# Kernel tuning notes

Hardware: AMD Instinct MI355X
Metric: run time of the kernel (lower is better)

The kernel has to match this reference:

```python
"""One inference step of a hybrid diffusion / flow-matching backbone (4 interleaved layers).

Layer i uses token mixer (i mod 4). The mixers are 0 = multi-scale pooling, 1 = grouped-query attention
with QK-norm and 2-D axial rotary positions, 2 = differential attention, and 3 = windowed GQA
(+-128 tokens) with a learned per-head sink logit. Every layer is followed by a gated ConvFFN.
Every sub-layer is pre-RMSNorm plus adaLN modulation (shift, scale, gate) from SiLU(cond). Context
tokens use the learned vector c_ctx as cond, and latent tokens use the per-request c.

Context tokens form an un-noised prefix of the same trunk. They read only context tokens. Latent
tokens attend in one softmax to their latent keys (all of them, or their band) plus all context keys.
Pooling and the FFN convolution treat context and latent as separate sequences.

Inputs:
  x_prompt      (BATCH, SEQ, D_MODEL)          context tokens of group (i)
  x_sample      (DEC_BATCH, DEC_SEQ, D_MODEL)  noisy latent tokens of group (ii), grid width GRID_W
  cache_gqa_k / cache_gqa_v  (DEC_BATCH, N_GQA, PAST_LEN, N_KV, HEAD_DIM)
  cache_diff_k  (DEC_BATCH, N_DIFF, PAST_LEN, DIFF_HEADS, 2, HEAD_DIM)
  cache_diff_v  (DEC_BATCH, N_DIFF, PAST_LEN, DIFF_HEADS, 2*HEAD_DIM)
  cache_win_k / cache_win_v  (DEC_BATCH, N_WIN, PAST_LEN, N_KV, HEAD_DIM)
  c             (DEC_BATCH, D_MODEL)  conditioning of the denoising requests
  c_ctx         (D_MODEL,)            learned conditioning vector of context tokens
  followed by the weights.
Output tuple (y_prompt, y_sample, gqa_k, gqa_v, diff_k, diff_v, win_k, win_v):
  y_prompt (BATCH, SEQ, D_MODEL), y_sample (DEC_BATCH, DEC_SEQ, D_MODEL).
  The remaining six arrays are the context keys/values of group (i), with leading dim BATCH and
  PAST_LEN replaced by SEQ, in the same layouts as the cache_* inputs.
"""
import math
import jax, jax.numpy as jnp
from jax import lax

D_MODEL = 1024
BATCH = 16
SEQ = 256
DEPTH = 4
DEC_BATCH = 2
DEC_SEQ = 1024
PAST_LEN = 256

GRID_W = 64
N_MIXERS = 4
HEAD_DIM = 64
N_HEADS = D_MODEL // HEAD_DIM
N_KV = N_HEADS // 4
GQA_GROUP = N_HEADS // N_KV
DIFF_HEADS = D_MODEL // (2 * HEAD_DIM)
POOL_WINDOWS = (2, 4, 8, 16)
POOL_GROUPS = len(POOL_WINDOWS)
POOL_CH = D_MODEL // POOL_GROUPS
WINDOW = 128
Q_BLOCK = 128
D_FF = ((8 * D_MODEL // 3 + 127) // 128) * 128
CONV_W = 3
ROPE_THETA = 10000.0
EPS = 1e-6
NEG = -1e30
N_POOL = (DEPTH + 3) // 4
N_GQA = (DEPTH + 2) // 4
N_DIFF = (DEPTH + 1) // 4
N_WIN = DEPTH // 4


F32 = jnp.float32


def rmsnorm(x, g):
    xf = x.astype(F32)
    y = xf * lax.rsqrt(jnp.mean(xf * xf, axis=-1, keepdims=True) + EPS)
    return (y * g.astype(F32)).astype(x.dtype)


def modulation(cvec, w_mod, b_mod):
    m = jax.nn.silu(cvec) @ w_mod + b_mod
    return jnp.split(m, 6, axis=-1)


def modulate(h, shift, scale):
    return h * (1 + scale) + shift


def rope_tables(S):
    rows = S // GRID_W
    row = jnp.repeat(jnp.arange(rows), GRID_W).astype(F32)
    col = jnp.tile(jnp.arange(GRID_W), rows).astype(F32)
    half = HEAD_DIM // 2
    inv = ROPE_THETA ** (-jnp.arange(0, half, 2, dtype=F32) / half)
    ang = jnp.stack([row[:, None] * inv, col[:, None] * inv], axis=1)
    return jnp.cos(ang), jnp.sin(ang)


def apply_rope(x, cos, sin):
    shp = x.shape
    xa = x.astype(F32).reshape(shp[:-1] + (2, 2, HEAD_DIM // 4))
    x1, x2 = xa[..., 0, :], xa[..., 1, :]
    bshape = (shp[1],) + (1,) * (x.ndim - 3) + (2, HEAD_DIM // 4)
    cs, sn = cos.reshape(bshape), sin.reshape(bshape)
    out = jnp.stack([x1 * cs - x2 * sn, x2 * cs + x1 * sn], axis=-2)
    return out.reshape(shp).astype(x.dtype)


def pool_mix(h, w_pool, scale):
    B, S, D = h.shape
    hf = h.astype(F32)
    cs = jnp.concatenate([jnp.zeros((B, 1, D), F32), jnp.cumsum(hf, axis=1)], axis=1)
    t = jnp.arange(S)
    outs = []
    for g, w in enumerate(POOL_WINDOWS):
        lo = jnp.clip(t - w // 2, 0, S)
        hi = jnp.clip(t - w // 2 + w, 0, S)
        sl = slice(g * POOL_CH, (g + 1) * POOL_CH)
        csg = cs[:, :, sl]
        cnt = (hi - lo).astype(F32)[None, :, None]
        pooled = (csg[:, hi] - csg[:, lo]) / cnt - hf[:, :, sl]
        outs.append(pooled.astype(h.dtype) @ w_pool[g])
    return jnp.concatenate(outs, axis=-1) * scale


def conv_ffn(h, w_in, conv_w, conv_b, w_out):
    u = h @ w_in
    up = jnp.pad(u, ((0, 0), (1, 1), (0, 0)))
    uc = up[:, :-2] * conv_w[0] + up[:, 1:-1] * conv_w[1] + up[:, 2:] * conv_w[2] + conv_b
    a, b = jnp.split(uc, 2, axis=-1)
    return (jax.nn.silu(a) * b) @ w_out


def gqa_proj(h, w_qkv, qn, kn):
    B, S, _ = h.shape
    qkv = h @ w_qkv
    nq, nk = N_HEADS * HEAD_DIM, N_KV * HEAD_DIM
    q = qkv[..., :nq].reshape(B, S, N_HEADS, HEAD_DIM)
    k = qkv[..., nq:nq + nk].reshape(B, S, N_KV, HEAD_DIM)
    v = qkv[..., nq + nk:].reshape(B, S, N_KV, HEAD_DIM)
    return rmsnorm(q, qn), rmsnorm(k, kn), v


def gqa_attend(q, k, v, sink=None):
    B, S, H, Dh = q.shape
    nb = S // Q_BLOCK
    qb = q.reshape(B, nb, Q_BLOCK, N_KV, GQA_GROUP, Dh).transpose(1, 0, 2, 3, 4, 5)
    scale = Dh ** -0.5

    def one(qblk):
        s = jnp.einsum('bqkgd,blkd->bkgql', qblk, k).astype(F32) * scale
        if sink is not None:
            col = jnp.broadcast_to(sink.astype(F32).reshape(1, N_KV, GQA_GROUP, 1, 1), s.shape[:-1] + (1,))
            p = jax.nn.softmax(jnp.concatenate([s, col], axis=-1), axis=-1)[..., :-1]
        else:
            p = jax.nn.softmax(s, axis=-1)
        return jnp.einsum('bkgql,blkd->bqkgd', p.astype(v.dtype), v)

    o = lax.map(one, qb)
    return o.transpose(1, 0, 2, 3, 4, 5).reshape(B, S, H * Dh)


def window_attend(q, k_lat, v_lat, k_ctx, v_ctx, sink):
    B, S, H, Dh = q.shape
    nb = S // Q_BLOCK
    scale = Dh ** -0.5

    def band(a):
        ap = jnp.pad(a, ((0, 0), (WINDOW, WINDOW), (0, 0), (0, 0)))
        ab = ap.reshape(B, nb + 2, Q_BLOCK, N_KV, Dh)
        return jnp.concatenate([ab[:, :-2], ab[:, 1:-1], ab[:, 2:]], axis=2)

    kw, vw = band(k_lat), band(v_lat)
    qb = q.reshape(B, nb, Q_BLOCK, N_KV, GQA_GROUP, Dh)
    s_loc = jnp.einsum('bnqkgd,bnlkd->bnkgql', qb, kw).astype(F32) * scale
    s_ctx = jnp.einsum('bnqkgd,blkd->bnkgql', qb, k_ctx).astype(F32) * scale
    qi = jnp.arange(Q_BLOCK)[:, None]
    kj = jnp.arange(3 * Q_BLOCK)[None, :]
    kpos = jnp.arange(nb)[:, None, None] * Q_BLOCK - Q_BLOCK + kj
    valid = (jnp.abs(kj - Q_BLOCK - qi) <= WINDOW)[None] & (kpos >= 0) & (kpos < S)
    s_loc = jnp.where(valid[None, :, None, None], s_loc, NEG)
    col = jnp.broadcast_to(sink.astype(F32).reshape(1, 1, N_KV, GQA_GROUP, 1, 1), s_loc.shape[:-1] + (1,))
    p = jax.nn.softmax(jnp.concatenate([s_loc, s_ctx, col], axis=-1), axis=-1)
    nl = 3 * Q_BLOCK
    p_loc = p[..., :nl].astype(v_lat.dtype)
    p_ctx = p[..., nl:-1].astype(v_lat.dtype)
    o = jnp.einsum('bnkgql,bnlkd->bnqkgd', p_loc, vw) + jnp.einsum('bnkgql,blkd->bnqkgd', p_ctx, v_ctx)
    return o.reshape(B, S, H * Dh)


def diff_proj(h, w_qkv, qn, kn):
    B, S, _ = h.shape
    qkv = h @ w_qkv
    q = qkv[..., :D_MODEL].reshape(B, S, DIFF_HEADS, 2, HEAD_DIM)
    k = qkv[..., D_MODEL:2 * D_MODEL].reshape(B, S, DIFF_HEADS, 2, HEAD_DIM)
    v = qkv[..., 2 * D_MODEL:].reshape(B, S, DIFF_HEADS, 2 * HEAD_DIM)
    return rmsnorm(q, qn), rmsnorm(k, kn), v


def diff_attend(q, k, v, lam):
    B, S, H, _, Dh = q.shape
    nb = S // Q_BLOCK
    qb = q.reshape(B, nb, Q_BLOCK, H, 2, Dh).transpose(1, 0, 2, 3, 4, 5)
    scale = Dh ** -0.5

    def one(qblk):
        s = jnp.einsum('bqhcd,blhcd->bhcql', qblk, k).astype(F32) * scale
        p = jax.nn.softmax(s, axis=-1)
        pd = p[:, :, 0] - lam * p[:, :, 1]
        return jnp.einsum('bhql,blhe->bqhe', pd.astype(v.dtype), v)

    o = lax.map(one, qb)
    return o.transpose(1, 0, 2, 3, 4).reshape(B, S, H, 2 * Dh)


def diff_lambda(lq1, lk1, lq2, lk2, lambda_init):
    return (jnp.exp(jnp.sum(lq1.astype(F32) * lk1.astype(F32)))
            - jnp.exp(jnp.sum(lq2.astype(F32) * lk2.astype(F32))) + lambda_init)


def diff_out(o, sub_g, lambda_init, w_o):
    B, S = o.shape[:2]
    o = rmsnorm(o, sub_g) * (1.0 - lambda_init)
    return o.reshape(B, S, D_MODEL) @ w_o


def setup_inputs(seed: int = 0) -> dict:
    key = jax.random.key(seed)
    ks = iter(jax.random.split(key, 64))
    nrm = lambda shape, s=1.0: jax.random.normal(next(ks), shape, F32) * s
    D, F = D_MODEL, D_FF
    return {
        "x_prompt": nrm((BATCH, SEQ, D)),
        "x_sample": nrm((DEC_BATCH, DEC_SEQ, D)),
        "cache_gqa_k": nrm((DEC_BATCH, N_GQA, PAST_LEN, N_KV, HEAD_DIM)),
        "cache_gqa_v": nrm((DEC_BATCH, N_GQA, PAST_LEN, N_KV, HEAD_DIM)),
        "cache_diff_k": nrm((DEC_BATCH, N_DIFF, PAST_LEN, DIFF_HEADS, 2, HEAD_DIM)),
        "cache_diff_v": nrm((DEC_BATCH, N_DIFF, PAST_LEN, DIFF_HEADS, 2 * HEAD_DIM)),
        "cache_win_k": nrm((DEC_BATCH, N_WIN, PAST_LEN, N_KV, HEAD_DIM)),
        "cache_win_v": nrm((DEC_BATCH, N_WIN, PAST_LEN, N_KV, HEAD_DIM)),
        "c": nrm((DEC_BATCH, D)),
        "c_ctx": nrm((D,)),
        "norm1_g": 1.0 + nrm((DEPTH, D), 0.05),
        "norm2_g": 1.0 + nrm((DEPTH, D), 0.05),
        "w_mod": nrm((DEPTH, D, 6 * D), 0.5 * D ** -0.5),
        "b_mod": nrm((DEPTH, 6 * D), 0.02),
        "ffn_w_in": nrm((DEPTH, D, 2 * F), D ** -0.5),
        "ffn_conv_w": nrm((DEPTH, CONV_W, 2 * F), CONV_W ** -0.5),
        "ffn_conv_b": nrm((DEPTH, 2 * F), 0.02),
        "ffn_w_out": nrm((DEPTH, F, D), F ** -0.5),
        "pool_w": nrm((N_POOL, POOL_GROUPS, POOL_CH, POOL_CH), POOL_CH ** -0.5),
        "pool_scale": 1.0 + nrm((N_POOL, D), 0.1),
        "gqa_w_qkv": nrm((N_GQA, D, (N_HEADS + 2 * N_KV) * HEAD_DIM), D ** -0.5),
        "gqa_q_norm": 1.0 + nrm((N_GQA, HEAD_DIM), 0.05),
        "gqa_k_norm": 1.0 + nrm((N_GQA, HEAD_DIM), 0.05),
        "gqa_w_o": nrm((N_GQA, N_HEADS * HEAD_DIM, D), (N_HEADS * HEAD_DIM) ** -0.5),
        "diff_w_qkv": nrm((N_DIFF, D, 3 * D), D ** -0.5),
        "diff_q_norm": 1.0 + nrm((N_DIFF, HEAD_DIM), 0.05),
        "diff_k_norm": 1.0 + nrm((N_DIFF, HEAD_DIM), 0.05),
        "diff_lambda_q1": nrm((N_DIFF, HEAD_DIM), 0.1),
        "diff_lambda_k1": nrm((N_DIFF, HEAD_DIM), 0.1),
        "diff_lambda_q2": nrm((N_DIFF, HEAD_DIM), 0.1),
        "diff_lambda_k2": nrm((N_DIFF, HEAD_DIM), 0.1),
        "diff_sub_norm": 1.0 + nrm((N_DIFF, 2 * HEAD_DIM), 0.05),
        "diff_w_o": nrm((N_DIFF, D, D), D ** -0.5),
        "win_w_qkv": nrm((N_WIN, D, (N_HEADS + 2 * N_KV) * HEAD_DIM), D ** -0.5),
        "win_q_norm": 1.0 + nrm((N_WIN, HEAD_DIM), 0.05),
        "win_k_norm": 1.0 + nrm((N_WIN, HEAD_DIM), 0.05),
        "win_sink": nrm((N_WIN, N_HEADS), 0.5),
        "win_w_o": nrm((N_WIN, N_HEADS * HEAD_DIM, D), (N_HEADS * HEAD_DIM) ** -0.5),
    }


def reference(x_prompt, x_sample, cache_gqa_k, cache_gqa_v, cache_diff_k, cache_diff_v,
              cache_win_k, cache_win_v, c, c_ctx, norm1_g, norm2_g, w_mod, b_mod,
              ffn_w_in, ffn_conv_w, ffn_conv_b, ffn_w_out, pool_w, pool_scale,
              gqa_w_qkv, gqa_q_norm, gqa_k_norm, gqa_w_o,
              diff_w_qkv, diff_q_norm, diff_k_norm, diff_lambda_q1, diff_lambda_k1,
              diff_lambda_q2, diff_lambda_k2, diff_sub_norm, diff_w_o,
              win_w_qkv, win_q_norm, win_k_norm, win_sink, win_w_o):
    xp, xs = x_prompt, x_sample
    cos, sin = rope_tables(xs.shape[1])
    gk, gv, dk, dv, wk, wv = [], [], [], [], [], []
    for i in range(DEPTH):
        m, j = i % N_MIXERS, i // N_MIXERS
        p_sh1, p_sc1, p_g1, p_sh2, p_sc2, p_g2 = modulation(c_ctx, w_mod[i], b_mod[i])
        s_sh1, s_sc1, s_g1, s_sh2, s_sc2, s_g2 = [t[:, None, :] for t in modulation(c, w_mod[i], b_mod[i])]
        hp = modulate(rmsnorm(xp, norm1_g[i]), p_sh1, p_sc1)
        hs = modulate(rmsnorm(xs, norm1_g[i]), s_sh1, s_sc1)
        if m == 0:
            op = pool_mix(hp, pool_w[j], pool_scale[j])
            os_ = pool_mix(hs, pool_w[j], pool_scale[j])
        elif m == 1:
            q, k, v = gqa_proj(hp, gqa_w_qkv[j], gqa_q_norm[j], gqa_k_norm[j])
            gk.append(k); gv.append(v)
            op = gqa_attend(q, k, v) @ gqa_w_o[j]
            q, k, v = gqa_proj(hs, gqa_w_qkv[j], gqa_q_norm[j], gqa_k_norm[j])
            q, k = apply_rope(q, cos, sin), apply_rope(k, cos, sin)
            k_all = jnp.concatenate([cache_gqa_k[:, j], k], axis=1)
            v_all = jnp.concatenate([cache_gqa_v[:, j], v], axis=1)
            os_ = gqa_attend(q, k_all, v_all) @ gqa_w_o[j]
        elif m == 2:
            lam_init = 0.8 - 0.6 * math.exp(-0.3 * i)
            lam = diff_lambda(diff_lambda_q1[j], diff_lambda_k1[j], diff_lambda_q2[j], diff_lambda_k2[j], lam_init)
            q, k, v = diff_proj(hp, diff_w_qkv[j], diff_q_norm[j], diff_k_norm[j])
            dk.append(k); dv.append(v)
            op = diff_out(diff_attend(q, k, v, lam), diff_sub_norm[j], lam_init, diff_w_o[j])
            q, k, v = diff_proj(hs, diff_w_qkv[j], diff_q_norm[j], diff_k_norm[j])
            q, k = apply_rope(q, cos, sin), apply_rope(k, cos, sin)
            k_all = jnp.concatenate([cache_diff_k[:, j], k], axis=1)
            v_all = jnp.concatenate([cache_diff_v[:, j], v], axis=1)
            os_ = diff_out(diff_attend(q, k_all, v_all, lam), diff_sub_norm[j], lam_init, diff_w_o[j])
        else:
            q, k, v = gqa_proj(hp, win_w_qkv[j], win_q_norm[j], win_k_norm[j])
            wk.append(k); wv.append(v)
            op = gqa_attend(q, k, v, win_sink[j]) @ win_w_o[j]
            q, k, v = gqa_proj(hs, win_w_qkv[j], win_q_norm[j], win_k_norm[j])
            q, k = apply_rope(q, cos, sin), apply_rope(k, cos, sin)
            os_ = window_attend(q, k, v, cache_win_k[:, j], cache_win_v[:, j], win_sink[j]) @ win_w_o[j]
        xp = xp + p_g1 * op
        xs = xs + s_g1 * os_
        hp = modulate(rmsnorm(xp, norm2_g[i]), p_sh2, p_sc2)
        hs = modulate(rmsnorm(xs, norm2_g[i]), s_sh2, s_sc2)
        xp = xp + p_g2 * conv_ffn(hp, ffn_w_in[i], ffn_conv_w[i], ffn_conv_b[i], ffn_w_out[i])
        xs = xs + s_g2 * conv_ffn(hs, ffn_w_in[i], ffn_conv_w[i], ffn_conv_b[i], ffn_w_out[i])
    new_gqa_k = jnp.stack(gk, axis=1)
    new_gqa_v = jnp.stack(gv, axis=1)
    new_diff_k = jnp.stack(dk, axis=1)
    new_diff_v = jnp.stack(dv, axis=1)
    new_win_k = jnp.stack(wk, axis=1)
    new_win_v = jnp.stack(wv, axis=1)
    return (xp, xs, new_gqa_k, new_gqa_v, new_diff_k, new_diff_v, new_win_k, new_win_v)
```

## Files before the change

kernel.hip:

```cpp
#ifndef HOST_EMU
#include <hip/hip_runtime.h>
#include <hip/hip_cooperative_groups.h>
#include <cstdio>
#include <cstdint>
#include <cmath>
namespace cg = cooperative_groups;
#endif

#ifndef CFG_BATCH
#define CFG_BATCH 16
#endif
#ifndef CFG_DFF
#define CFG_DFF 2816
#endif

namespace cfg {
constexpr int D = 1024, BATCH = CFG_BATCH, SEQ = 256, DEC_BATCH = 2, DEC_SEQ = 1024, PAST = 256;
constexpr int TCTX = BATCH * SEQ, TLAT = DEC_BATCH * DEC_SEQ, T = TCTX + TLAT;
constexpr int DFF = CFG_DFF, DFF2 = 2 * DFF;
constexpr int NCOND = 3, MODW = 6 * D;
constexpr float EPS = 1e-6f;
}
using namespace cfg;

typedef unsigned short bf16_t;
#ifdef HOST_EMU
static inline float bf2f(bf16_t v) { unsigned u = (unsigned)v << 16; float f; memcpy(&f, &u, 4); return f; }
static inline bf16_t f2bf(float f) { unsigned u; memcpy(&u, &f, 4); return (bf16_t)((u + 0x7fffu + ((u >> 16) & 1u)) >> 16); }
#else
__device__ __forceinline__ float bf2f(bf16_t v) { return __uint_as_float((unsigned)v << 16); }
__device__ __forceinline__ bf16_t f2bf(float f) { unsigned u = __float_as_uint(f); return (bf16_t)((u + 0x7fffu + ((u >> 16) & 1u)) >> 16); }
#endif

__device__ __forceinline__ int tok_cond(int t) { return t < TCTX ? 0 : 1 + (t - TCTX) / DEC_SEQ; }
__device__ __forceinline__ void tok_seq(int t, int& s0, int& L) {
  if (t < TCTX) { s0 = (t / SEQ) * SEQ; L = SEQ; } else { s0 = TCTX + ((t - TCTX) / DEC_SEQ) * DEC_SEQ; L = DEC_SEQ; }
}
__device__ __forceinline__ float silu_f(float x) { return x / (1.0f + expf(-x)); }

#ifdef HOST_EMU
static inline long opaque_tid() { return (long)blockIdx.x * blockDim.x + threadIdx.x; }
#else
__device__ __forceinline__ long opaque_tid() { int t = (int)(blockIdx.x * blockDim.x + threadIdx.x); asm volatile("" : "+v"(t)); return (long)t; }
#endif
#define GRID_STRIDE(idx, total) \
  for (long idx = opaque_tid(), _gs = (long)gridDim.x * blockDim.x; idx < (long)(total); idx += _gs)

__device__ void nk_copy_x(const float* xp, const float* xs, float* X) {
  GRID_STRIDE(i, (long)T * D) X[i] = i < (long)TCTX * D ? xp[i] : xs[i - (long)TCTX * D];
}

__device__ void nk_mod(const float* c, const float* c_ctx, const float* w_mod, const float* b_mod, float* MOD, int nlayer) {
  GRID_STRIDE(i, (long)nlayer * NCOND * MODW) {
    const int n = (int)(i % MODW), cd = (int)((i / MODW) % NCOND), l = (int)(i / ((long)MODW * NCOND));
    const float* cv = cd == 0 ? c_ctx : c + (cd - 1) * D;
    const float* w = w_mod + (long)l * D * MODW + n;
    float acc = 0.f;
    for (int k = 0; k < D; ++k) acc += silu_f(cv[k]) * w[(long)k * MODW];
    MOD[i] = acc + b_mod[(long)l * MODW + n];
  }
}

__device__ void nk_rope_table(float* ROPE) {
  GRID_STRIDE(i, (long)DEC_SEQ * 32) {
    const int pos = (int)(i / 32), a = (int)((i / 16) % 2), f = (int)(i % 16);
    const float inv = powf(10000.0f, -(float)(2 * f) / 32.0f), ang = (a == 0 ? (float)(pos / 64) : (float)(pos % 64)) * inv;
    ROPE[2 * i] = cosf(ang); ROPE[2 * i + 1] = sinf(ang);
  }
}

__device__ void nk_wt(const float* W, int K, int N, bf16_t* WT) {
  GRID_STRIDE(i, (long)K * N) { const int n = (int)(i / K), k = (int)(i % K); WT[i] = f2bf(W[(long)k * N + n]); }
}

__device__ void nk_rstd(const float* X, float* RSTD) {
  GRID_STRIDE(t, T) {
    const float* x = X + t * D; float ss = 0.f;
    for (int d = 0; d < D; ++d) ss += x[d] * x[d];
    RSTD[t] = 1.0f / sqrtf(ss / (float)D + EPS);
  }
}

__device__ void nk_normmod(const float* X, const float* RSTD, const float* g, const float* MODl, int sh_chunk, int sc_chunk, bf16_t* Hb) {
  GRID_STRIDE(i, (long)T * D) {
    const int t = (int)(i / D), d = (int)(i % D); const float* m = MODl + (long)tok_cond(t) * MODW;
    Hb[i] = f2bf(X[i] * RSTD[t] * g[d] * (1.0f + m[sc_chunk * D + d]) + m[sh_chunk * D + d]);
  }
}

__device__ void nk_gemm_bf(const bf16_t* A, int lda, const bf16_t* Bt, int ldb, bf16_t* C, int ldc, int M, int N, int K) {
  GRID_STRIDE(i, (long)M * N) {
    const int t = (int)(i / N), n = (int)(i % N); const bf16_t* a = A + (long)t * lda; const bf16_t* b = Bt + (long)n * ldb;
    float acc = 0.f;
    for (int k = 0; k < K; ++k) acc += bf2f(a[k]) * bf2f(b[k]);
    C[(long)t * ldc + n] = f2bf(acc);
  }
}

__device__ void nk_gemm_res(const bf16_t* A, int lda, int a_pn_step, const bf16_t* Bt, int ldb, float* X, int M, int N, int K,
                            const float* MODl, int gate_chunk, const float* colscale) {
  GRID_STRIDE(i, (long)M * N) {
    const int t = (int)(i / N), n = (int)(i % N); const bf16_t* a = A + (long)t * lda + (n / 256) * a_pn_step; const bf16_t* b = Bt + (long)n * ldb;
    float acc = 0.f;
    for (int k = 0; k < K; ++k) acc += bf2f(a[k]) * bf2f(b[k]);
    if (colscale) acc *= colscale[n];
    X[(long)t * D + n] += MODl[(long)tok_cond(t) * MODW + gate_chunk * D + n] * acc;
  }
}

__device__ void nk_pool(const bf16_t* Hb, bf16_t* PDb) {
  GRID_STRIDE(i, (long)T * D) {
    const int t = (int)(i / D), d = (int)(i % D), g = d / 256, w = 2 << g; int s0, L; tok_seq(t, s0, L);
    const int pos = t - s0; int lo = pos - w / 2, hi = pos - w / 2 + w; lo = lo < 0 ? 0 : lo; hi = hi > L ? L : hi;
    float s = 0.f;
    for (int j = lo; j < hi; ++j) s += bf2f(Hb[(long)(s0 + j) * D + d]);
    PDb[i] = f2bf(s / (float)(hi - lo) - bf2f(Hb[i]));
  }
}

__device__ void nk_qknorm_rope(bf16_t* QKV, int ld, int nq, int nk, int kcol0, const float* qn, const float* kn, float* kout) {
  GRID_STRIDE(i, (long)T * (nq + nk)) {
    const int t = (int)(i / (nq + nk)), s = (int)(i % (nq + nk));
    bf16_t* v = QKV + (long)t * ld + (s < nq ? s * 64 : kcol0 + (s - nq) * 64); const float* w = s < nq ? qn : kn;
    float ss = 0.f;
    for (int d = 0; d < 64; ++d) ss += bf2f(v[d]) * bf2f(v[d]);
    const float r = 1.0f / sqrtf(ss / 64.0f + EPS);
    if (t < TCTX) {
      for (int d = 0; d < 64; ++d) { const float y = bf2f(v[d]) * r * w[d]; v[d] = f2bf(y); if (s >= nq) kout[(long)t * (nk * 64) + (s - nq) * 64 + d] = y; }
    } else {
      const int pos = (t - TCTX) % DEC_SEQ; const float prow = (float)(pos / 64), pcol = (float)(pos % 64);
      for (int a = 0; a < 2; ++a)
        for (int f = 0; f < 16; ++f) {
          const float inv = powf(10000.0f, -(float)(2 * f) / 32.0f), ang = (a == 0 ? prow : pcol) * inv, cs = cosf(ang), sn = sinf(ang);
          const int i1 = a * 32 + f, i2 = a * 32 + 16 + f; const float x1 = bf2f(v[i1]) * r * w[i1], x2 = bf2f(v[i2]) * r * w[i2];
          v[i1] = f2bf(x1 * cs - x2 * sn); v[i2] = f2bf(x2 * cs + x1 * sn);
        }
    }
  }
}

__device__ void nk_copy_cols_f(const bf16_t* S, int ld, int col0, int width, int rows, float* out) {
  GRID_STRIDE(i, (long)rows * width) { const int t = (int)(i / width), j = (int)(i % width); out[i] = bf2f(S[(long)t * ld + col0 + j]); }
}

__device__ __forceinline__ float dot64_bb(const bf16_t* a, const bf16_t* b) {
  float s = 0.f;
  for (int d = 0; d < 64; ++d) s += bf2f(a[d]) * bf2f(b[d]);
  return s;
}
__device__ __forceinline__ float dot64_bf(const bf16_t* a, const float* b) {
  float s = 0.f;
  for (int d = 0; d < 64; ++d) s += bf2f(a[d]) * bf2f(f2bf(b[d]));
  return s;
}

template <int MODE>
__device__ void nk_attn(const bf16_t* QKV, int ld, int kcol0, int vcol0, const float* ck, const float* cv, int cld,
                        const float* sink, const float* lq1, const float* lk1, const float* lq2, const float* lk2, float lam_init, bf16_t* O) {
  GRID_STRIDE(i, (long)T * 64) {
    const int t = (int)(i / 64), r = (int)(i % 64); const bool lat = t >= TCTX; int s0, L; tok_seq(t, s0, L);
    const int b = lat ? (t - TCTX) / DEC_SEQ : 0, ncache = lat ? PAST : 0;
    int jlo = 0, jhi = L - 1;
    if (MODE == 1 && lat) { const int pos = t - s0; jlo = pos - 128 < 0 ? 0 : pos - 128; jhi = pos + 128 > L - 1 ? L - 1 : pos + 128; }
    if (MODE != 2) {
      const int h = r / 4, ch = r % 4, koff = (h / 4) * 64, voff = (h / 4) * 64 + ch * 16; const bf16_t* q = QKV + (long)t * ld + h * 64;
      float m = -3.0e38f;
      for (int p = 0; p < ncache; ++p) m = fmaxf(m, dot64_bf(q, ck + (long)(b * PAST + p) * cld + koff) * 0.125f);
      for (int j = jlo; j <= jhi; ++j) m = fmaxf(m, dot64_bb(q, QKV + (long)(s0 + j) * ld + kcol0 + koff) * 0.125f);
      if (MODE == 1) m = fmaxf(m, sink[h]);
      float sum = 0.f, o[16];
#pragma unroll
      for (int e = 0; e < 16; ++e) o[e] = 0.f;
      for (int p = 0; p < ncache; ++p) {
        const float pr = expf(dot64_bf(q, ck + (long)(b * PAST + p) * cld + koff) * 0.125f - m); sum += pr; const float* v = cv + (long)(b * PAST + p) * cld + voff;
#pragma unroll
        for (int e = 0; e < 16; ++e) o[e] += pr * v[e];
      }
      for (int j = jlo; j <= jhi; ++j) {
        const float pr = expf(dot64_bb(q, QKV + (long)(s0 + j) * ld + kcol0 + koff) * 0.125f - m); sum += pr; const bf16_t* v = QKV + (long)(s0 + j) * ld + vcol0 + voff;
#pragma unroll
        for (int e = 0; e < 16; ++e) o[e] += pr * bf2f(v[e]);
      }
      if (MODE == 1) sum += expf(sink[h] - m);
#pragma unroll
      for (int e = 0; e < 16; ++e) O[(long)t * D + h * 64 + ch * 16 + e] = f2bf(o[e] / sum);
    } else {
      float d1 = 0.f, d2 = 0.f;
      for (int d = 0; d < 64; ++d) { d1 += lq1[d] * lk1[d]; d2 += lq2[d] * lk2[d]; }
      const float lam = expf(d1) - expf(d2) + lam_init;
      const int hd = r / 8, ch = r % 8, voff = hd * 128 + ch * 16; float res[16];
#pragma unroll
      for (int e = 0; e < 16; ++e) res[e] = 0.f;
      for (int c = 0; c < 2; ++c) {
        const int koff = hd * 128 + c * 64; const bf16_t* q = QKV + (long)t * ld + koff;
        float m = -3.0e38f;
        for (int p = 0; p < ncache; ++p) m = fmaxf(m, dot64_bf(q, ck + (long)(b * PAST + p) * cld + koff) * 0.125f);
        for (int j = jlo; j <= jhi; ++j) m = fmaxf(m, dot64_bb(q, QKV + (long)(s0 + j) * ld + kcol0 + koff) * 0.125f);
        float sum = 0.f, o[16];
#pragma unroll
        for (int e = 0; e < 16; ++e) o[e] = 0.f;
        for (int p = 0; p < ncache; ++p) {
          const float pr = expf(dot64_bf(q, ck + (long)(b * PAST + p) * cld + koff) * 0.125f - m); sum += pr; const float* v = cv + (long)(b * PAST + p) * cld + voff;
#pragma unroll
          for (int e = 0; e < 16; ++e) o[e] += pr * v[e];
        }
        for (int j = jlo; j <= jhi; ++j) {
          const float pr = expf(dot64_bb(q, QKV + (long)(s0 + j) * ld + kcol0 + koff) * 0.125f - m); sum += pr; const bf16_t* v = QKV + (long)(s0 + j) * ld + vcol0 + voff;
#pragma unroll
          for (int e = 0; e < 16; ++e) o[e] += pr * bf2f(v[e]);
        }
        const float f = (c == 0 ? 1.0f : -lam) / sum;
#pragma unroll
        for (int e = 0; e < 16; ++e) res[e] += f * o[e];
      }
#pragma unroll
      for (int e = 0; e < 16; ++e) O[(long)t * D + voff + e] = f2bf(res[e]);
    }
  }
}

__device__ void nk_subnorm(bf16_t* O, const float* sub_g, float factor) {
  GRID_STRIDE(i, (long)T * 8) {
    bf16_t* o = O + i * 128; float ss = 0.f;
    for (int e = 0; e < 128; ++e) ss += bf2f(o[e]) * bf2f(o[e]);
    const float r = factor / sqrtf(ss / 128.0f + EPS);
    for (int e = 0; e < 128; ++e) o[e] = f2bf(bf2f(o[e]) * r * sub_g[e]);
  }
}

__device__ void nk_convgate(const bf16_t* U, const float* cw, const float* cb, bf16_t* G) {
  GRID_STRIDE(i, (long)T * DFF) {
    const int t = (int)(i / DFF), f = (int)(i % DFF); int s0, L; tok_seq(t, s0, L); const int pos = t - s0; float uc[2];
#pragma unroll
    for (int hf = 0; hf < 2; ++hf) {
      const int col = hf * DFF + f; const bf16_t* u = U + (long)t * DFF2 + col;
      float a = bf2f(u[0]) * cw[DFF2 + col] + cb[col];
      if (pos > 0) a += bf2f(u[-DFF2]) * cw[col];
      if (pos < L - 1) a += bf2f(u[DFF2]) * cw[2 * DFF2 + col];
      uc[hf] = a;
    }
    G[i] = f2bf(silu_f(uc[0]) * uc[1]);
  }
}

#ifndef HOST_EMU
#ifndef USE_ENGINE
#define USE_ENGINE 1
#endif
namespace pg8 {
#define PG8_LAS __attribute__((address_space(3)))
typedef unsigned short bf16_t;
typedef short bf16x8 __attribute__((ext_vector_type(8)));
typedef float f32x4 __attribute__((ext_vector_type(4)));
typedef unsigned u32x4 __attribute__((ext_vector_type(4)));
constexpr int BM = 256, BK = 64, HALF = 128, HTB = HALF * BK * 2  , STAGE_BYTES = 8 * HTB, NXCD = 8, WGM = 8;

__host__ __device__ __forceinline__ int lds_byte(int r, int c) { const int st = (r >> 4) * 2 + (c >> 5), rr = r & 15, cc = c & 31, ob = rr * 64 + cc * 2; return st * 1024 + (ob ^ (((ob >> 9) & 1) << 5)); }
__host__ __device__ __forceinline__ void stage_rc(int b, int& R, int& C) { const int st = b / 1024, sb = b % 1024, swz = sb ^ (((sb >> 9) & 1) << 5); R = (st >> 1) * 16 + swz / 64; C = (st & 1) * 32 + (swz % 64) / 2; }
__host__ __device__ __forceinline__ int perm32(int rho) { const int n = rho >> 4, i = rho & 15; return 8 * (i >> 2) + 4 * n + (i & 3); }

struct Unit { int pm, pn; };
struct Gemm { const bf16_t* A; const bf16_t* Bt; int M, N, K, lda, ldb, a_pn_step; };

struct StaticOrder {
    int nM, nN, nwg, G, c;
    __host__ __device__ void init(int M, int N, int G_, int c_) { nM = M / BM; nN = N / BM; nwg = nM * nN; G = G_; c = c_; }
    __host__ __device__ bool next(int i, Unit& u) const {
        const long L = (long)i * G + c; if (L >= nwg) return false;
        int wgid = (int)L; { const int q = nwg / NXCD, r = nwg % NXCD, xcd = wgid % NXCD, off = wgid / NXCD; wgid = (xcd < r ? xcd * (q + 1) : r * (q + 1) + (xcd - r) * q) + off; }
        const int nig = WGM * nN, gid = wgid / nig, fm = gid * WGM, gsz = (nM - fm) < WGM ? (nM - fm) : WGM;
        u.pm = fm + ((wgid % nig) % gsz); u.pn = (wgid % nig) / gsz; return true;
    }
    __device__ __forceinline__ void a_ready(const Unit&) const {}
    __device__ __forceinline__ void done(const Unit&) const {}
};

__device__ __forceinline__ unsigned cvt_pk_bf16(float lo, float hi) { unsigned r; asm volatile("v_cvt_pk_bf16_f32 %0, %1, %2" : "=v"(r) : "v"(lo), "v"(hi)); return r; }
typedef float f32x2 __attribute__((ext_vector_type(2)));
__device__ __forceinline__ f32x2 gelu_pk(f32x2 v) {
    const f32x2 av = __builtin_elementwise_abs(v), d = av * 0.2316418882f + 1.0f;
    f32x2 t; t.x = __builtin_amdgcn_rcpf(d.x); t.y = __builtin_amdgcn_rcpf(d.y);
    f32x2 q = t * 0.5307027145f + (-0.7265760135f); q = q * t + 0.7107068705f; q = q * t + (-0.142248368f); q = q * t + 0.127414796f; q = q * t;
    const f32x2 s = (v * v) * (-0.72134752044f);
    f32x2 e; e.x = __builtin_amdgcn_exp2f(s.x); e.y = __builtin_amdgcn_exp2f(s.y);
    const f32x2 m = v * (q * e), r = v - m;
    f32x2 o; o.x = v.x < 0.f ? m.x : r.x; o.y = v.y < 0.f ? m.y : r.y; return o;
}

template <int ACT  > struct EpiBf16 {
    static constexpr bool PERM = true, AFTER_DRAIN = false; static_assert(ACT == 0 || ACT == 1, "EpiBf16: ACT is 0 (none) or 1 (gelu_pk)");
    bf16_t* O; int ldc; const float* bias; int split_cols; size_t split_stride; float scale0;
    __device__ __forceinline__ void operator()(const f32x4 (&acc)[2][2][4][2], const Unit& u, int wr, int wc, int fr, int fq) const {
        const int row0 = u.pm * BM + wr * 64 + fr; int colt = u.pn * BM; bf16_t* base = O;
        float sc = 1.f; if (split_cols) { const int t = colt / split_cols; base += (size_t)t * split_stride; colt -= t * split_cols; if (t == 0) sc = scale0; }
        const int col0 = colt + wc * 32 + 8 * fq, bcol0 = u.pn * BM + wc * 32 + 8 * fq;
        f32x4 bv[2][2];
#pragma unroll
        for (int bj = 0; bj < 2; ++bj)
#pragma unroll
            for (int n = 0; n < 2; ++n) bv[bj][n] = bias ? *(const f32x4*)(bias + bcol0 + bj * HALF + 4 * n) : (f32x4){0.f, 0.f, 0.f, 0.f};
#pragma unroll
        for (int ai = 0; ai < 2; ++ai)
#pragma unroll
            for (int m = 0; m < 4; ++m) { bf16_t* rowp = base + (size_t)(row0 + ai * HALF + m * 16) * ldc + col0;
#pragma unroll
                for (int bj = 0; bj < 2; ++bj) { f32x4 v0 = acc[ai][bj][m][0] + bv[bj][0], v1 = acc[ai][bj][m][1] + bv[bj][1];
                    if (ACT == 1) { f32x2 a = gelu_pk((f32x2){v0[0], v0[1]}), b = gelu_pk((f32x2){v0[2], v0[3]}), c = gelu_pk((f32x2){v1[0], v1[1]}), d = gelu_pk((f32x2){v1[2], v1[3]});
                        v0 = (f32x4){a.x, a.y, b.x, b.y}; v1 = (f32x4){c.x, c.y, d.x, d.y}; }
                    v0 = v0 * sc; v1 = v1 * sc; u32x4 w; w.x = cvt_pk_bf16(v0[0], v0[1]); w.y = cvt_pk_bf16(v0[2], v0[3]); w.z = cvt_pk_bf16(v1[0], v1[1]); w.w = cvt_pk_bf16(v1[2], v1[3]);
                    *(u32x4*)(rowp + bj * HALF) = w; } }
    }
};

struct EpiRes {
    static constexpr bool PERM = false, AFTER_DRAIN = false;
    float* X; const float* MODl; int gate_chunk; const float* colscale;
    __device__ __forceinline__ void operator()(const f32x4 (&acc)[2][2][4][2], const Unit& u, int wr, int wc, int fr, int fq) const {
        const int row0 = u.pm * BM + wr * 64 + fr, col0 = u.pn * BM + wc * 32 + 4 * fq;
        const int trow = u.pm * BM; const int cond = trow < TCTX ? 0 : 1 + (trow - TCTX) / DEC_SEQ;
        const float* gate = MODl + (size_t)cond * MODW + gate_chunk * D;
        f32x4 gv[2][2];
#pragma unroll
        for (int bj = 0; bj < 2; ++bj)
#pragma unroll
            for (int n = 0; n < 2; ++n) { gv[bj][n] = *(const f32x4*)(gate + col0 + bj * HALF + n * 16); if (colscale) gv[bj][n] = gv[bj][n] * *(const f32x4*)(colscale + col0 + bj * HALF + n * 16); }
#pragma unroll
        for (int ai = 0; ai < 2; ++ai)
#pragma unroll
            for (int m = 0; m < 4; ++m) { float* rowp = X + (size_t)(row0 + ai * HALF + m * 16) * D + col0;
#pragma unroll
                for (int bj = 0; bj < 2; ++bj)
#pragma unroll
                    for (int n = 0; n < 2; ++n) { f32x4* p = (f32x4*)(rowp + bj * HALF + n * 16); *p = *p + gv[bj][n] * acc[ai][bj][m][n]; }
                asm volatile("" ::: "memory"); }
    }
};

template <class Epi, class Sched, bool ALIGN_EPI = false, bool SP2 = false>
__device__ __forceinline__ void gemm_phase(PG8_LAS unsigned char* lds, const Gemm g, const Sched& S, const Epi& E) {
    const int tid = threadIdx.x, wid = __builtin_amdgcn_readfirstlane(tid >> 6), lane = tid & 63, wr = wid >> 2, wc = wid & 3, fr = lane & 15, fq = lane >> 4;
    const int K = g.K, nt = K / BK;
    unsigned voffA[2], voffB[2];
#pragma unroll
    for (int i = 0; i < 2; ++i) { int R, C; stage_rc(tid * 16 + i * 8192, R, C); const int Rb = Epi::PERM ? ((R & ~31) + perm32(R & 31)) : R;
        voffA[i] = (unsigned)(R * g.lda + C) * 2u; voffB[i] = (unsigned)(Rb * g.ldb + C) * 2u; }
    const size_t kstep = (size_t)(BK * 2);
    const size_t hstepA = (size_t)HALF * g.lda * 2, hstepB = (size_t)HALF * g.ldb * 2;
    const size_t tstepA = 2 * hstepA, tstepB = 2 * hstepB, pnstepA = (size_t)g.a_pn_step * 2;
    const unsigned ldsw = (unsigned)wid * 1024u;
    const int aoff = lds_byte(wr * 64 + fr, fq * 8), boff = lds_byte(wc * 32 + fr, fq * 8);
#define PG8_SA(b, h) (((b) * 2 + (h)) * HTB)
#define PG8_SB(b, h) ((4 + (b) * 2 + (h)) * HTB)
#define PG8_STAGE(bufoff, gbase, voff) do { _Pragma("unroll") for (int _i = 0; _i < 2; ++_i) \
        __builtin_amdgcn_global_load_lds((const unsigned*)((const char*)(gbase) + (voff)[_i]), (PG8_LAS unsigned*)(lds + (bufoff) + ldsw + _i * 8192), 16, 0, 0); } while (0)
#define PG8_LDA(dst, b, h) do { _Pragma("unroll") for (int m = 0; m < 4; ++m) _Pragma("unroll") for (int k = 0; k < 2; ++k) dst[m][k] = *(const PG8_LAS bf16x8*)(lds + PG8_SA(b, h) + aoff + m * 2048 + k * 1024); } while (0)
#define PG8_LDB(dst, b, h) do { _Pragma("unroll") for (int n = 0; n < 2; ++n) _Pragma("unroll") for (int k = 0; k < 2; ++k) dst[n][k] = *(const PG8_LAS bf16x8*)(lds + PG8_SB(b, h) + boff + n * 2048 + k * 1024); } while (0)
#define PG8_MMA(ai, bj, At, Bt) do { __builtin_amdgcn_s_setprio(1); _Pragma("unroll") for (int m = 0; m < 4; ++m) _Pragma("unroll") for (int n = 0; n < 2; ++n) _Pragma("unroll") for (int k = 0; k < 2; ++k) \
        acc[ai][bj][m][n] = __builtin_amdgcn_mfma_f32_16x16x32_bf16(Bt[n][k], At[m][k], acc[ai][bj][m][n], 0, 0, 0); __builtin_amdgcn_s_setprio(0); } while (0)
#define PG8_WAIT_V(n) asm volatile("s_waitcnt vmcnt(" #n ")" ::: "memory")
#define PG8_WAIT_L(n) asm volatile("s_waitcnt lgkmcnt(" #n ")" ::: "memory")
#define PG8_BAR __builtin_amdgcn_s_barrier()
#define PG8_SCHED __builtin_amdgcn_sched_barrier(0)
    Unit cur, nxt; int ui = 0;
    if (!S.next(0, cur)) return;
    f32x4 acc[2][2][4][2];
#pragma unroll
    for (int a = 0; a < 2; ++a)
#pragma unroll
        for (int b = 0; b < 2; ++b)
#pragma unroll
            for (int m = 0; m < 4; ++m)
#pragma unroll
                for (int n = 0; n < 2; ++n) acc[a][b][m][n] = (f32x4){0.f, 0.f, 0.f, 0.f};
    bf16x8 At[4][2], B0[2][2], B1[2][2];
    const char* cA = (const char*)g.A + (size_t)cur.pm * tstepA + (size_t)cur.pn * pnstepA; const char* cB = (const char*)g.Bt + (size_t)cur.pn * tstepB;
    S.a_ready(cur);
    if constexpr (SP2) {
        PG8_STAGE(PG8_SB(0, 0), cB, voffB); PG8_STAGE(PG8_SB(0, 1), cB + hstepB, voffB); PG8_STAGE(PG8_SA(0, 0), cA, voffA); PG8_STAGE(PG8_SA(0, 1), cA + hstepA, voffA);
        if (wr == 1) PG8_BAR;
        PG8_WAIT_V(2); PG8_BAR;
        PG8_STAGE(PG8_SB(1, 0), cB + kstep, voffB); PG8_STAGE(PG8_SA(1, 0), cA + kstep, voffA); PG8_STAGE(PG8_SB(1, 1), cB + hstepB + kstep, voffB);
        PG8_WAIT_V(6); PG8_BAR;
    } else {
        PG8_STAGE(PG8_SB(0, 0), cB, voffB); PG8_STAGE(PG8_SA(0, 0), cA, voffA); PG8_STAGE(PG8_SB(0, 1), cB + hstepB, voffB); PG8_STAGE(PG8_SA(0, 1), cA + hstepA, voffA);
        if (wr == 1) PG8_BAR;
        PG8_WAIT_V(4); PG8_BAR;
        PG8_STAGE(PG8_SB(1, 0), cB + kstep, voffB); PG8_STAGE(PG8_SA(1, 0), cA + kstep, voffA); PG8_STAGE(PG8_SB(1, 1), cB + hstepB + kstep, voffB);
        PG8_WAIT_V(6); PG8_BAR;
    }
    for (;;) {
        const bool has_next = S.next(ui + 1, nxt);
        const char* nA = has_next ? (const char*)g.A + (size_t)nxt.pm * tstepA + (size_t)nxt.pn * pnstepA : cA; const char* nB = has_next ? (const char*)g.Bt + (size_t)nxt.pn * tstepB : cB;
        for (int t = 0; t < nt; t += 2) {
            const bool last = (t == nt - 2);
            const char* a1 = cA + (size_t)(t + 1) * kstep;
            const char* a2 = last ? nA : cA + (size_t)(t + 2) * kstep; const char* b2 = last ? nB : cB + (size_t)(t + 2) * kstep;
            const char* a3 = a2 + kstep; const char* b3 = b2 + kstep;
            if (last && has_next) S.a_ready(nxt);
            if constexpr (SP2) {
            PG8_LDB(B0, 0, 0); PG8_LDB(B1, 0, 1); PG8_SCHED; PG8_LDA(At, 0, 0); PG8_STAGE(PG8_SA(1, 1), a1 + hstepA, voffA);
            PG8_WAIT_V(8); PG8_WAIT_L(0); PG8_BAR; PG8_MMA(0, 0, At, B0); PG8_MMA(0, 1, At, B1); PG8_BAR; PG8_SCHED;
            PG8_LDA(At, 0, 1); PG8_STAGE(PG8_SB(0, 0), b2, voffB); PG8_STAGE(PG8_SB(0, 1), b2 + hstepB, voffB); PG8_STAGE(PG8_SA(0, 0), a2, voffA);
            PG8_WAIT_V(8); PG8_WAIT_L(0); PG8_BAR; PG8_MMA(1, 0, At, B0); PG8_MMA(1, 1, At, B1); PG8_BAR; PG8_SCHED;
            PG8_LDB(B0, 1, 0); PG8_LDB(B1, 1, 1); PG8_SCHED; PG8_LDA(At, 1, 0); PG8_STAGE(PG8_SA(0, 1), a2 + hstepA, voffA);
            PG8_WAIT_V(8); PG8_WAIT_L(0); PG8_BAR; PG8_MMA(0, 0, At, B0); PG8_MMA(0, 1, At, B1); PG8_BAR; PG8_SCHED;
            PG8_LDA(At, 1, 1); PG8_STAGE(PG8_SB(1, 0), b3, voffB); PG8_STAGE(PG8_SB(1, 1), b3 + hstepB, voffB); PG8_STAGE(PG8_SA(1, 0), a3, voffA);
            PG8_WAIT_V(8); PG8_WAIT_L(0); PG8_BAR; PG8_MMA(1, 0, At, B0); PG8_MMA(1, 1, At, B1); PG8_BAR; PG8_SCHED;
            } else {
            PG8_LDB(B0, 0, 0); PG8_SCHED; PG8_LDA(At, 0, 0); PG8_STAGE(PG8_SA(1, 1), a1 + hstepA, voffA);
            PG8_WAIT_L(8); PG8_BAR; PG8_WAIT_L(0); PG8_MMA(0, 0, At, B0); PG8_BAR; PG8_SCHED;
            PG8_LDB(B1, 0, 1); PG8_STAGE(PG8_SB(0, 0), b2, voffB);
            PG8_BAR; PG8_WAIT_L(0); PG8_MMA(0, 1, At, B1); PG8_BAR;
            PG8_LDA(At, 0, 1); PG8_STAGE(PG8_SA(0, 0), a2, voffA);
            PG8_BAR; PG8_WAIT_L(0); PG8_MMA(1, 0, At, B0); PG8_BAR; PG8_SCHED;
            PG8_STAGE(PG8_SB(0, 1), b2 + hstepB, voffB);
            PG8_WAIT_V(6); PG8_BAR; PG8_MMA(1, 1, At, B1); PG8_BAR;
            PG8_LDB(B0, 1, 0); PG8_SCHED; PG8_LDA(At, 1, 0); PG8_STAGE(PG8_SA(0, 1), a2 + hstepA, voffA);
            PG8_WAIT_L(8); PG8_BAR; PG8_WAIT_L(0); PG8_MMA(0, 0, At, B0); PG8_BAR; PG8_SCHED;
            PG8_LDB(B1, 1, 1); PG8_STAGE(PG8_SB(1, 0), b3, voffB);
            PG8_BAR; PG8_WAIT_L(0); PG8_MMA(0, 1, At, B1); PG8_BAR;
            PG8_LDA(At, 1, 1); PG8_STAGE(PG8_SA(1, 0), a3, voffA);
            PG8_BAR; PG8_WAIT_L(0); PG8_MMA(1, 0, At, B0); PG8_BAR; PG8_SCHED;
            PG8_STAGE(PG8_SB(1, 1), b3 + hstepB, voffB);
            PG8_WAIT_V(6); PG8_BAR; PG8_MMA(1, 1, At, B1); PG8_BAR;
            }
        }
        if constexpr (ALIGN_EPI) { if (wr == 0) PG8_BAR; }
        if constexpr (!Epi::AFTER_DRAIN) { E(acc, cur, wr, wc, fr, fq); S.done(cur); }
        if (!has_next) break;
#pragma unroll
        for (int a = 0; a < 2; ++a)
#pragma unroll
            for (int b = 0; b < 2; ++b)
#pragma unroll
                for (int m = 0; m < 4; ++m)
#pragma unroll
                    for (int n = 0; n < 2; ++n) acc[a][b][m][n] = (f32x4){0.f, 0.f, 0.f, 0.f};
        cur = nxt; cA = nA; cB = nB; ++ui;
        if constexpr (ALIGN_EPI) { if (wr == 1) PG8_BAR; }
    }
    PG8_WAIT_V(0);
    if constexpr (!ALIGN_EPI) { if (wr == 0) PG8_BAR; }
    PG8_BAR;
    if constexpr (Epi::AFTER_DRAIN) { E.fused(acc, cur, wr, wc, fr, fq, lds, wid, lane); S.done(cur); }
#undef PG8_SA
#undef PG8_SB
#undef PG8_STAGE
#undef PG8_LDA
#undef PG8_LDB
#undef PG8_MMA
#undef PG8_WAIT_V
#undef PG8_WAIT_L
#undef PG8_BAR
#undef PG8_SCHED
}
}
#endif

enum { I_XP, I_XS, I_CGK, I_CGV, I_CDK, I_CDV, I_CWK, I_CWV, I_C, I_CCTX, I_N1G, I_N2G, I_WMOD, I_BMOD, I_FWIN, I_FCW, I_FCB, I_FWOUT,
       I_POOLW, I_POOLS, I_GQKV, I_GQN, I_GKN, I_GWO, I_DQKV, I_DQN, I_DKN, I_DLQ1, I_DLK1, I_DLQ2, I_DLK2, I_DSUB, I_DWO,
       I_WQKV, I_WQN, I_WKN, I_WSINK, I_WWO, N_IN };
struct Params { const float* in[N_IN]; float* out; unsigned char* ws; };

constexpr size_t MiB = (size_t)1 << 20;
constexpr size_t WS_CTL = 1 * MiB + 576 * 1024, CTL_ZERO_BYTES = 16384;
constexpr size_t WS_MOD = 0, WS_RSTD = 1 * MiB, WS_ROPE = 1 * MiB + 256 * 1024;
constexpr size_t WS_WIN = 2 * MiB;
constexpr size_t WS_WOUT = WS_WIN + (size_t)4 * DFF2 * D * 2;
constexpr size_t WS_GQKV = WS_WOUT + (size_t)4 * D * DFF * 2;
constexpr size_t WS_GWO = WS_GQKV + (size_t)1536 * D * 2, WS_DQKV = WS_GWO + (size_t)D * D * 2, WS_DWO = WS_DQKV + (size_t)3072 * D * 2;
constexpr size_t WS_WQKV = WS_DWO + (size_t)D * D * 2, WS_WWO = WS_WQKV + (size_t)1536 * D * 2, WS_POOL = WS_WWO + (size_t)D * D * 2;
constexpr size_t WS_HB = WS_POOL + (size_t)1024 * 256 * 2;
constexpr size_t WS_UB = WS_HB + (size_t)T * D * 2;
constexpr size_t WS_QKV = WS_UB, WS_OB = WS_QKV + (size_t)T * 3072 * 2, WS_PD = WS_QKV;
constexpr size_t UB_BYTES = ((size_t)T * DFF2 * 2 > (size_t)T * 4096 * 2) ? (size_t)T * DFF2 * 2 : (size_t)T * 4096 * 2;
constexpr size_t WS_GB = WS_UB + UB_BYTES;
constexpr size_t WS_END = WS_GB + (size_t)T * DFF * 2;
static_assert(WS_END <= 256 * MiB, "d_ws map");

constexpr int STEPS_PER_LAYER = 13, N_PRE = 3, N_STEPS = N_PRE + 4 * STEPS_PER_LAYER;

struct Ctx {
  float* out; unsigned char* ws;
  __device__ __forceinline__ float* X() const { return out; }
  __device__ __forceinline__ float* o_gk() const { return out + (size_t)T * D; }
  __device__ __forceinline__ float* o_gv() const { return o_gk() + (size_t)TCTX * 256; }
  __device__ __forceinline__ float* o_dk() const { return o_gv() + (size_t)TCTX * 256; }
  __device__ __forceinline__ float* o_dv() const { return o_dk() + (size_t)TCTX * 1024; }
  __device__ __forceinline__ float* o_wk() const { return o_dv() + (size_t)TCTX * 1024; }
  __device__ __forceinline__ float* o_wv() const { return o_wk() + (size_t)TCTX * 256; }
  __device__ __forceinline__ float* MOD() const { return (float*)(ws + WS_MOD); }
  __device__ __forceinline__ float* RSTD() const { return (float*)(ws + WS_RSTD); }
  __device__ __forceinline__ float* ROPE() const { return (float*)(ws + WS_ROPE); }
  __device__ __forceinline__ bf16_t* bf(size_t off) const { return (bf16_t*)(ws + off); }
  __device__ __forceinline__ bf16_t* WinT() const { return bf(WS_WIN); }
  __device__ __forceinline__ bf16_t* WoutT() const { return bf(WS_WOUT); }
  __device__ __forceinline__ bf16_t* GqkvT() const { return bf(WS_GQKV); }
  __device__ __forceinline__ bf16_t* GwoT() const { return bf(WS_GWO); }
  __device__ __forceinline__ bf16_t* DqkvT() const { return bf(WS_DQKV); }
  __device__ __forceinline__ bf16_t* DwoT() const { return bf(WS_DWO); }
  __device__ __forceinline__ bf16_t* WqkvT() const { return bf(WS_WQKV); }
  __device__ __forceinline__ bf16_t* WwoT() const { return bf(WS_WWO); }
  __device__ __forceinline__ bf16_t* PoolT() const { return bf(WS_POOL); }
  __device__ __forceinline__ bf16_t* Hb() const { return bf(WS_HB); }
  __device__ __forceinline__ bf16_t* Ub() const { return bf(WS_UB); }
  __device__ __forceinline__ bf16_t* QKVb() const { return bf(WS_QKV); }
  __device__ __forceinline__ bf16_t* Ob() const { return bf(WS_OB); }
  __device__ __forceinline__ bf16_t* PDb() const { return bf(WS_PD); }
  __device__ __forceinline__ bf16_t* Gb() const { return bf(WS_GB); }
};
__device__ __forceinline__ Ctx make_ctx(const Params& P) { Ctx c; c.out = P.out; c.ws = P.ws; return c; }

struct GemmDesc { const bf16_t* A; int lda, a_pn_step; const bf16_t* Bt; int ldb, N, K; bool res; bf16_t* C; int ldc; int gate_chunk; const float* colscale; };
__device__ __forceinline__ bool gemm_desc(int step, const Params& P, const Ctx& c, GemmDesc& g) {
  if (step < N_PRE) return false;
  const int l = (step - N_PRE) / STEPS_PER_LAYER, s = (step - N_PRE) % STEPS_PER_LAYER;
  g.a_pn_step = 0; g.colscale = nullptr; g.C = nullptr; g.ldc = 0; g.gate_chunk = 0; g.res = false;
  if (s == 2 && l != 0) { const int N = (l == 2) ? 3072 : 1536; g.A = c.Hb(); g.lda = D; g.Bt = c.bf(l == 1 ? WS_GQKV : (l == 2 ? WS_DQKV : WS_WQKV)); g.ldb = D; g.N = N; g.K = D; g.C = c.QKVb(); g.ldc = N; return true; }
  if (s == 7) {
    g.res = true; g.gate_chunk = 2;
    if (l == 0) { g.A = c.PDb(); g.lda = D; g.a_pn_step = 256; g.Bt = c.PoolT(); g.ldb = 256; g.N = D; g.K = 256; g.colscale = P.in[I_POOLS]; }
    else { g.A = c.Ob(); g.lda = D; g.Bt = c.bf(l == 1 ? WS_GWO : (l == 2 ? WS_DWO : WS_WWO)); g.ldb = D; g.N = D; g.K = D; }
    return true;
  }
  if (s == 10) { g.A = c.Hb(); g.lda = D; g.Bt = c.WinT() + (size_t)l * DFF2 * D; g.ldb = D; g.N = DFF2; g.K = D; g.C = c.Ub(); g.ldc = DFF2; return true; }
  if (s == 12) { g.res = true; g.gate_chunk = 5; g.A = c.Gb(); g.lda = DFF; g.Bt = c.WoutT() + (size_t)l * D * DFF; g.ldb = DFF; g.N = D; g.K = DFF; return true; }
  return false;
}

__device__ __forceinline__ void naive_step(int step, const Params& P, const Ctx& c) {
#define IN(i) (P.in[i])
  if (step == 0) { nk_copy_x(IN(I_XP), IN(I_XS), c.X()); return; }
  if (step == 1) { nk_mod(IN(I_C), IN(I_CCTX), IN(I_WMOD), IN(I_BMOD), c.MOD(), 4); nk_rope_table(c.ROPE()); return; }
  if (step == 2) {
    for (int l = 0; l < 4; ++l) { nk_wt(IN(I_FWIN) + (size_t)l * D * DFF2, D, DFF2, c.WinT() + (size_t)l * DFF2 * D); nk_wt(IN(I_FWOUT) + (size_t)l * DFF * D, DFF, D, c.WoutT() + (size_t)l * D * DFF); }
    nk_wt(IN(I_GQKV), D, 1536, c.GqkvT()); nk_wt(IN(I_GWO), D, D, c.GwoT()); nk_wt(IN(I_DQKV), D, 3072, c.DqkvT()); nk_wt(IN(I_DWO), D, D, c.DwoT());
    nk_wt(IN(I_WQKV), D, 1536, c.WqkvT()); nk_wt(IN(I_WWO), D, D, c.WwoT());
    for (int g = 0; g < 4; ++g) nk_wt(IN(I_POOLW) + g * 256 * 256, 256, 256, c.PoolT() + g * 256 * 256);
    return;
  }
  const int l = (step - N_PRE) / STEPS_PER_LAYER, s = (step - N_PRE) % STEPS_PER_LAYER;
  const float* MODl = c.MOD() + (long)l * NCOND * MODW;
  const bool gq = (l == 1 || l == 3);
  const float* qn = IN(l == 1 ? I_GQN : I_WQN); const float* kn = IN(l == 1 ? I_GKN : I_WKN);
  const float* ck = IN(l == 1 ? I_CGK : I_CWK); const float* cv = IN(l == 1 ? I_CGV : I_CWV);
  const float lam_init = 0.8f - 0.6f * expf(-0.3f * (float)l);
  GemmDesc g;
  if (gemm_desc(step, P, c, g)) {
    if (g.res) nk_gemm_res(g.A, g.lda, g.a_pn_step, g.Bt, g.ldb, c.X(), T, g.N, g.K, MODl, g.gate_chunk, g.colscale);
    else nk_gemm_bf(g.A, g.lda, g.Bt, g.ldb, g.C, g.ldc, T, g.N, g.K);
    return;
  }
  switch (s) {
    case 0: nk_rstd(c.X(), c.RSTD()); break;
    case 1: nk_normmod(c.X(), c.RSTD(), IN(I_N1G) + l * D, MODl, 0, 1, c.Hb()); break;
    case 2: if (l == 0) nk_pool(c.Hb(), c.PDb()); break;
    case 3:
      if (l == 0) break;
      if (gq) { nk_qknorm_rope(c.QKVb(), 1536, 16, 4, 1024, qn, kn, l == 1 ? c.o_gk() : c.o_wk()); nk_copy_cols_f(c.QKVb(), 1536, 1280, 256, TCTX, l == 1 ? c.o_gv() : c.o_wv()); }
      else { nk_qknorm_rope(c.QKVb(), 3072, 16, 16, 1024, IN(I_DQN), IN(I_DKN), c.o_dk()); nk_copy_cols_f(c.QKVb(), 3072, 2048, 1024, TCTX, c.o_dv()); }
      break;
    case 5:
      if (l == 0) break;
      if (l == 1) nk_attn<0>(c.QKVb(), 1536, 1024, 1280, ck, cv, 256, nullptr, nullptr, nullptr, nullptr, nullptr, 0.f, c.Ob());
      else if (l == 3) nk_attn<1>(c.QKVb(), 1536, 1024, 1280, ck, cv, 256, IN(I_WSINK), nullptr, nullptr, nullptr, nullptr, 0.f, c.Ob());
      else nk_attn<2>(c.QKVb(), 3072, 1024, 2048, IN(I_CDK), IN(I_CDV), 1024, nullptr, IN(I_DLQ1), IN(I_DLK1), IN(I_DLQ2), IN(I_DLK2), lam_init, c.Ob());
      break;
    case 6: if (l == 2) nk_subnorm(c.Ob(), IN(I_DSUB), 1.0f - lam_init); break;
    case 8: nk_rstd(c.X(), c.RSTD()); break;
    case 9: nk_normmod(c.X(), c.RSTD(), IN(I_N2G) + l * D, MODl, 3, 4, c.Hb()); break;
    case 11: nk_convgate(c.Ub(), IN(I_FCW) + (long)l * 3 * DFF2, IN(I_FCB) + (long)l * DFF2, c.Gb()); break;
    default: break;
  }
#undef IN
}
__device__ __forceinline__ bool step_is_noop(int step) {
  if (step < N_PRE) return false;
  const int l = (step - N_PRE) / STEPS_PER_LAYER, s = (step - N_PRE) % STEPS_PER_LAYER;
  if (s == 4) return true;
  if (l == 0 && (s == 3 || s == 5)) return true;
  if (l != 2 && s == 6) return true;
  return false;
}


#ifndef HOST_EMU
#define LAS __attribute__((address_space(3)))
typedef float f32x4 __attribute__((ext_vector_type(4)));
typedef float f32x2 __attribute__((ext_vector_type(2)));
typedef unsigned u32x4 __attribute__((ext_vector_type(4)));
typedef unsigned u32x2 __attribute__((ext_vector_type(2)));
typedef __bf16 bf16x2_t __attribute__((ext_vector_type(2)));
__device__ __forceinline__ unsigned pk_bf16(float lo, float hi) { f32x2 v = {lo, hi}; bf16x2_t b = __builtin_convertvector(v, bf16x2_t); return __builtin_bit_cast(unsigned, b); }
__device__ __forceinline__ float bf_lo(unsigned u) { return __uint_as_float(u << 16); }
__device__ __forceinline__ float bf_hi(unsigned u) { return __uint_as_float(u & 0xffff0000u); }
__device__ __forceinline__ int opaque_i(int v) { asm volatile("" : "+v"(v)); return v; }
__device__ __forceinline__ float wave_sum(float v) {
#pragma unroll
  for (int o = 1; o < 64; o <<= 1) v += __shfl_xor(v, o);
  return v;
}
struct WaveId { int lane, wave, gw, ngw; };
__device__ __forceinline__ WaveId wave_id() { WaveId w; const int tid = opaque_i((int)threadIdx.x); w.lane = tid & 63; w.wave = __builtin_amdgcn_readfirstlane(tid >> 6); w.gw = (int)blockIdx.x * 8 + w.wave; w.ngw = (int)gridDim.x * 8; return w; }

__device__ __forceinline__ void ph_norm(const float* X, const float* g, const float* MODl, int sh_chunk, int sc_chunk, bf16_t* Hb) {
  const WaveId w = wave_id();
  for (int t = w.gw; t < T; t += w.ngw) {
    const f32x4* xr = (const f32x4*)(X + (size_t)t * D) + w.lane;
    f32x4 v[4]; float ss = 0.f;
#pragma unroll
    for (int j = 0; j < 4; ++j) { v[j] = xr[64 * j]; ss += (v[j].x * v[j].x + v[j].y * v[j].y) + (v[j].z * v[j].z + v[j].w * v[j].w); }
    const float rstd = 1.0f / sqrtf(wave_sum(ss) / (float)D + EPS);
    const float* m = MODl + (size_t)tok_cond(t) * MODW;
    u32x2* o = (u32x2*)(Hb + (size_t)t * D) + w.lane;
#pragma unroll
    for (int j = 0; j < 4; ++j) {
      const int col = 4 * w.lane + 256 * j;
      const f32x4 gg = *(const f32x4*)(g + col), sc = *(const f32x4*)(m + sc_chunk * D + col), sh = *(const f32x4*)(m + sh_chunk * D + col);
      const f32x4 y = v[j] * rstd * gg * (1.0f + sc) + sh;
      u32x2 pk; pk.x = pk_bf16(y.x, y.y); pk.y = pk_bf16(y.z, y.w); o[64 * j] = pk;
    }
  }
}

__device__ __forceinline__ void unpack8(const u32x4 r, float (&x)[8]) { x[0] = bf_lo(r.x); x[1] = bf_hi(r.x); x[2] = bf_lo(r.y); x[3] = bf_hi(r.y); x[4] = bf_lo(r.z); x[5] = bf_hi(r.z); x[6] = bf_lo(r.w); x[7] = bf_hi(r.w); }
__device__ __forceinline__ u32x4 pack8(const float (&y)[8]) { u32x4 r; r.x = pk_bf16(y[0], y[1]); r.y = pk_bf16(y[2], y[3]); r.z = pk_bf16(y[4], y[5]); r.w = pk_bf16(y[6], y[7]); return r; }

__device__ __forceinline__ void ph_pool(const bf16_t* Hb, bf16_t* PDb) {
  const int tid0 = opaque_i((int)(blockIdx.x * blockDim.x + threadIdx.x)), nth = (int)(gridDim.x * blockDim.x);
  for (int i = tid0; i < T * 128; i += nth) {
    const int t = i >> 7, c8 = i & 127, g = c8 >> 5, wdw = 2 << g; int s0, L; tok_seq(t, s0, L);
    const int pos = t - s0; int lo = pos - wdw / 2, hi = pos - wdw / 2 + wdw; lo = lo < 0 ? 0 : lo; hi = hi > L ? L : hi;
    float acc[8], x[8];
#pragma unroll
    for (int e = 0; e < 8; ++e) acc[e] = 0.f;
    for (int j = lo; j < hi; ++j) { unpack8(*(const u32x4*)(Hb + (size_t)(s0 + j) * D + 8 * c8), x);
#pragma unroll
      for (int e = 0; e < 8; ++e) acc[e] += x[e]; }
    unpack8(*(const u32x4*)(Hb + (size_t)t * D + 8 * c8), x);
    const float cnt = (float)(hi - lo); float y[8];
#pragma unroll
    for (int e = 0; e < 8; ++e) y[e] = acc[e] / cnt - x[e];
    *(u32x4*)(PDb + (size_t)t * D + 8 * c8) = pack8(y);
  }
}

__device__ __forceinline__ void ph_qkpost(bf16_t* QKV, int ld, int nq, int nk, int nv, int kcol0, int vcol0, const float* qn, const float* kn, const float* rope, float* kout, float* vout) {
  const WaveId w = wave_id(); const int NG = (nq + nk + nv) >> 3, sl = w.lane >> 3, j = w.lane & 7;
  for (int it = w.gw; it < T * NG; it += w.ngw) {
    const int t = it / NG, sg = it - t * NG, slot = sg * 8 + sl; const bool lat = t >= TCTX;
    const int kind = slot < nq ? 0 : (slot < nq + nk ? 1 : 2);
    const int col = kind == 0 ? slot * 64 : (kind == 1 ? kcol0 + (slot - nq) * 64 : vcol0 + (slot - nq - nk) * 64);
    bf16_t* p = QKV + (size_t)t * ld + col + 8 * j;
    float x[8], y[8]; unpack8(*(const u32x4*)p, x);
    float ss = 0.f;
#pragma unroll
    for (int e = 0; e < 8; ++e) ss += x[e] * x[e];
    ss += __shfl_xor(ss, 1); ss += __shfl_xor(ss, 2); ss += __shfl_xor(ss, 4);
    const float r = 1.0f / sqrtf(ss / 64.0f + EPS);
    const float* wp = (kind == 1 ? kn : qn) + 8 * j; const f32x4 w0 = *(const f32x4*)wp, w1 = *(const f32x4*)(wp + 4);
    y[0] = x[0] * r * w0.x; y[1] = x[1] * r * w0.y; y[2] = x[2] * r * w0.z; y[3] = x[3] * r * w0.w;
    y[4] = x[4] * r * w1.x; y[5] = x[5] * r * w1.y; y[6] = x[6] * r * w1.z; y[7] = x[7] * r * w1.w;
    if (lat) {
      const int pos = (t - TCTX) % DEC_SEQ, a = j >> 2; const f32x4* tb = (const f32x4*)(rope + ((size_t)(pos * 2 + a) * 16 + 8 * (j & 1)) * 2);
      const bool x2side = (j & 2) != 0;
#pragma unroll
      for (int e2 = 0; e2 < 4; ++e2) { const f32x4 cs = tb[e2];
        const float p0 = __shfl_xor(y[2 * e2], 2), p1 = __shfl_xor(y[2 * e2 + 1], 2);
        y[2 * e2] = x2side ? y[2 * e2] * cs.x + p0 * cs.y : y[2 * e2] * cs.x - p0 * cs.y;
        y[2 * e2 + 1] = x2side ? y[2 * e2 + 1] * cs.z + p1 * cs.w : y[2 * e2 + 1] * cs.z - p1 * cs.w; }
    }
    if (kind != 2) *(u32x4*)p = pack8(y);
    if (!lat) {
      if (kind == 1) { float* o = kout + (size_t)t * (nk * 64) + (slot - nq) * 64 + 8 * j; *(f32x4*)o = (f32x4){y[0], y[1], y[2], y[3]}; *(f32x4*)(o + 4) = (f32x4){y[4], y[5], y[6], y[7]}; }
      if (kind == 2) { float* o = vout + (size_t)t * (nv * 64) + (slot - nq - nk) * 64 + 8 * j; *(f32x4*)o = (f32x4){x[0], x[1], x[2], x[3]}; *(f32x4*)(o + 4) = (f32x4){x[4], x[5], x[6], x[7]}; }
    }
  }
}

__device__ __forceinline__ void ph_convgate(const bf16_t* U, const float* cw, const float* cb, bf16_t* G) {
  constexpr int NCG = DFF / 8;
  const int tid0 = opaque_i((int)(blockIdx.x * blockDim.x + threadIdx.x)), nth = (int)(gridDim.x * blockDim.x);
  for (int i = tid0; i < (T / 16) * NCG; i += nth) {
    const int rc = i / NCG, cg = i - rc * NCG, r0 = rc * 16; int s0, L; tok_seq(r0, s0, L); const int pos0 = r0 - s0;
    float w0[2][8], w1[2][8], w2[2][8], bb[2][8];
#pragma unroll
    for (int hf = 0; hf < 2; ++hf) { const int col = hf * DFF + 8 * cg;
#pragma unroll
      for (int e = 0; e < 8; ++e) { w0[hf][e] = cw[col + e]; w1[hf][e] = cw[DFF2 + col + e]; w2[hf][e] = cw[2 * DFF2 + col + e]; bb[hf][e] = cb[col + e]; } }
    float up[2][8], uc[2][8], un[2][8];
#pragma unroll
    for (int hf = 0; hf < 2; ++hf) {
      const bf16_t* base = U + (size_t)r0 * DFF2 + hf * DFF + 8 * cg;
      if (pos0 > 0) unpack8(*(const u32x4*)(base - DFF2), up[hf]); else {
#pragma unroll
        for (int e = 0; e < 8; ++e) up[hf][e] = 0.f; }
      unpack8(*(const u32x4*)base, uc[hf]);
    }
    for (int r = 0; r < 16; ++r) {
      const bool has_next = pos0 + r + 1 < L;
#pragma unroll
      for (int hf = 0; hf < 2; ++hf) {
        const bf16_t* nx = U + (size_t)(r0 + r + 1) * DFF2 + hf * DFF + 8 * cg;
        if (has_next) unpack8(*(const u32x4*)nx, un[hf]); else {
#pragma unroll
          for (int e = 0; e < 8; ++e) un[hf][e] = 0.f; }
      }
      float y[8];
#pragma unroll
      for (int e = 0; e < 8; ++e) {
        const float a = uc[0][e] * w1[0][e] + bb[0][e] + up[0][e] * w0[0][e] + un[0][e] * w2[0][e];
        const float b = uc[1][e] * w1[1][e] + bb[1][e] + up[1][e] * w0[1][e] + un[1][e] * w2[1][e];
        y[e] = a / (1.0f + __expf(-a)) * b;
      }
      *(u32x4*)(G + (size_t)(r0 + r) * DFF + 8 * cg) = pack8(y);
#pragma unroll
      for (int hf = 0; hf < 2; ++hf)
#pragma unroll
        for (int e = 0; e < 8; ++e) { up[hf][e] = uc[hf][e]; uc[hf][e] = un[hf][e]; }
    }
  }
}

__device__ __forceinline__ void transpose_item(const float* W, int K, int N, bf16_t* WT, LAS float* scr, int item, int lane) {
  const int nblk = N / 32, kb = item / nblk, nb = item % nblk, k0 = 64 * kb, n0 = 32 * nb;
#pragma unroll 8
  for (int i = 0; i < 32; ++i) { const int kk = 2 * i + (lane >> 5); scr[kk * 33 + (lane & 31)] = W[(size_t)(k0 + kk) * N + n0 + (lane & 31)]; }
  asm volatile("s_waitcnt lgkmcnt(0)" ::: "memory");
  const int c = lane & 7;
#pragma unroll
  for (int j = 0; j < 4; ++j) { const int n = (lane >> 3) + 8 * j; const LAS float* sp = scr + (8 * c) * 33 + n;
    u32x4 o; o.x = pk_bf16(sp[0 * 33], sp[1 * 33]); o.y = pk_bf16(sp[2 * 33], sp[3 * 33]); o.z = pk_bf16(sp[4 * 33], sp[5 * 33]); o.w = pk_bf16(sp[6 * 33], sp[7 * 33]);
    *(u32x4*)(WT + (size_t)(n0 + n) * K + k0 + 8 * c) = o; }
  asm volatile("s_waitcnt lgkmcnt(0)" ::: "memory");
}

__device__ __forceinline__ void ph_prologue(const Params& P, const Ctx& c, LAS unsigned char* lds) {
  const WaveId w = wave_id(); const int tid = opaque_i((int)threadIdx.x);
  {
    LAS float* S = (LAS float*)lds;
    LAS float* red = (LAS float*)(lds + 12288);
    for (int i = tid; i < 3 * D; i += 512) { const int cd = i / D, k = i - cd * D; const float v = cd == 0 ? P.in[I_CCTX][k] : P.in[I_C][(cd - 1) * D + k]; S[i] = v / (1.0f + expf(-v)); }
    __syncthreads();
    for (int item = (int)blockIdx.x; item < 4 * 48; item += (int)gridDim.x) {
      const int l = item / 48, n0 = (item % 48) * 128, h = w.lane >> 5, n4 = w.lane & 31;
      const float* W = P.in[I_WMOD] + (size_t)l * D * MODW + n0 + 4 * n4;
      f32x4 acc[3] = {{0.f, 0.f, 0.f, 0.f}, {0.f, 0.f, 0.f, 0.f}, {0.f, 0.f, 0.f, 0.f}};
#pragma unroll 8
      for (int i = 0; i < 64; ++i) { const int k = 128 * w.wave + 2 * i + h; const f32x4 wv = *(const f32x4*)(W + (size_t)k * MODW);
        acc[0] += S[k] * wv; acc[1] += S[D + k] * wv; acc[2] += S[2 * D + k] * wv; }
#pragma unroll
      for (int cd = 0; cd < 3; ++cd) { acc[cd].x += __shfl_xor(acc[cd].x, 32); acc[cd].y += __shfl_xor(acc[cd].y, 32); acc[cd].z += __shfl_xor(acc[cd].z, 32); acc[cd].w += __shfl_xor(acc[cd].w, 32); }
      if (h == 0) {
#pragma unroll
        for (int cd = 0; cd < 3; ++cd) *(LAS f32x4*)(red + (w.wave * 3 + cd) * 128 + 4 * n4) = acc[cd]; }
      __syncthreads();
      if (tid < 384) { const int cd = tid >> 7, nn = tid & 127; float sum = P.in[I_BMOD][(size_t)l * MODW + n0 + nn];
#pragma unroll
        for (int ww = 0; ww < 8; ++ww) sum += red[(ww * 3 + cd) * 128 + nn];
        c.MOD()[((size_t)l * NCOND + cd) * MODW + n0 + nn] = sum; }
      __syncthreads();
    }
  }
  for (int t = w.gw; t < T; t += w.ngw) {
    const f32x4* src = (const f32x4*)(t < TCTX ? P.in[I_XP] + (size_t)t * D : P.in[I_XS] + (size_t)(t - TCTX) * D) + w.lane; f32x4* dst = (f32x4*)(c.X() + (size_t)t * D) + w.lane;
#pragma unroll
    for (int j = 0; j < 4; ++j) dst[64 * j] = src[64 * j];
  }
  for (int i = (int)blockIdx.x * 512 + tid; i < DEC_SEQ * 32; i += (int)gridDim.x * 512) {
    const int pos = i / 32, a = (i / 16) % 2, f = i % 16;
    const float inv = powf(10000.0f, -(float)(2 * f) / 32.0f), ang = (a == 0 ? (float)(pos / 64) : (float)(pos % 64)) * inv;
    c.ROPE()[2 * i] = cosf(ang); c.ROPE()[2 * i + 1] = sinf(ang);
  }
  __syncthreads();
  {
    LAS float* scr = (LAS float*)(lds + w.wave * 16384);
    constexpr int I_IN = (D / 64) * (DFF2 / 32), I_OUT = (DFF / 64) * (D / 32), I_Q15 = (D / 64) * (1536 / 32), I_Q30 = (D / 64) * (3072 / 32), I_O = (D / 64) * (D / 32), I_P = (256 / 64) * (256 / 32);
    constexpr int NITEMS = 4 * I_IN + 4 * I_OUT + 2 * I_Q15 + I_Q30 + 3 * I_O + 4 * I_P;
    for (int it = w.gw; it < NITEMS; it += w.ngw) {
      int r = it;
      if (r < 4 * I_IN) { const int l = r / I_IN; transpose_item(P.in[I_FWIN] + (size_t)l * D * DFF2, D, DFF2, c.WinT() + (size_t)l * DFF2 * D, scr, r % I_IN, w.lane); continue; } r -= 4 * I_IN;
      if (r < 4 * I_OUT) { const int l = r / I_OUT; transpose_item(P.in[I_FWOUT] + (size_t)l * DFF * D, DFF, D, c.WoutT() + (size_t)l * D * DFF, scr, r % I_OUT, w.lane); continue; } r -= 4 * I_OUT;
      if (r < I_Q15) { transpose_item(P.in[I_GQKV], D, 1536, c.GqkvT(), scr, r, w.lane); continue; } r -= I_Q15;
      if (r < I_Q15) { transpose_item(P.in[I_WQKV], D, 1536, c.WqkvT(), scr, r, w.lane); continue; } r -= I_Q15;
      if (r < I_Q30) { transpose_item(P.in[I_DQKV], D, 3072, c.DqkvT(), scr, r, w.lane); continue; } r -= I_Q30;
      if (r < I_O) { transpose_item(P.in[I_GWO], D, D, c.GwoT(), scr, r, w.lane); continue; } r -= I_O;
      if (r < I_O) { transpose_item(P.in[I_DWO], D, D, c.DwoT(), scr, r, w.lane); continue; } r -= I_O;
      if (r < I_O) { transpose_item(P.in[I_WWO], D, D, c.WwoT(), scr, r, w.lane); continue; } r -= I_O;
      { const int g = r / I_P; transpose_item(P.in[I_POOLW] + g * 256 * 256, 256, 256, c.PoolT() + g * 256 * 256, scr, r % I_P, w.lane); }
    }
  }
  __syncthreads();
}
#endif


#ifndef HOST_EMU
namespace att {
typedef short bf16x8 __attribute__((ext_vector_type(8)));
typedef short s16x4 __attribute__((ext_vector_type(4)));
constexpr float SC = 0.125f * 1.4426950408889634f, LOG2E = 1.4426950408889634f, NEGBIG = -1.0e30f;
constexpr int OFF_K = 0, OFF_V = 32768, OFF_COMB = 73728;
struct Args {
  const bf16_t* QKV; int ld, kcol0, vcol0; const float* ck; const float* cv; int cld; const float* sink;
  const float* lq1; const float* lk1; const float* lq2; const float* lk2; float lam_init; const float* sub_g; bf16_t* O;
};
__device__ __forceinline__ s16x4 tr_read(const LAS unsigned char* p) { return __builtin_bit_cast(s16x4, __builtin_amdgcn_ds_read_tr16_b64_v4i16((LAS s16x4*)p)); }

template <int MODE>
__device__ __forceinline__ void unit(const Args& A, bool lat, int b, int hh, int chunk, float lam, LAS unsigned char* lds) {
  constexpr int KW = MODE == 2 ? 128 : 64, NDB = KW / 16, KROWB = KW * 2, VROWB = KW * 2 + 32, RPU = MODE == 2 ? 64 : 32, CPR = KW / 8, NCH = CPR / 8;
  constexpr int KBUF = 16384, VBUF = 20480;
  const int tid = opaque_i((int)threadIdx.x), lane = tid & 63, wave = __builtin_amdgcn_readfirstlane(tid >> 6), c = lane & 15, g = lane >> 4;
  const int s0 = lat ? TCTX + b * DEC_SEQ : b * SEQ, L = lat ? DEC_SEQ : SEQ, p0 = chunk * RPU;
  const int qpos = p0 + (MODE == 2 ? (wave & 3) * 16 : (wave & 1) * 16) + c;
  const int map = MODE == 2 ? (wave >> 2) : 0;
  const int hcol = MODE == 2 ? hh * 128 + map * 64 : (hh * 4 + (wave >> 1)) * 64;
  const int kcol = A.kcol0 + hh * KW, vcol = A.vcol0 + hh * KW, ccol = hh * KW;
  const int ncache = lat ? PAST / 64 : 0;
  int tlo = 0, thi = L / 64 - 1;
  if (MODE == 1 && lat) { const int lo = p0 - 128 < 0 ? 0 : p0 - 128, hi = p0 + RPU - 1 + 128 > L - 1 ? L - 1 : p0 + RPU - 1 + 128; tlo = lo / 64; thi = hi / 64; }
  const int NT = ncache + (thi - tlo + 1);
  bf16x8 qf[2];
  { const bf16_t* qp = A.QKV + (size_t)(s0 + qpos) * A.ld + hcol + 8 * g; qf[0] = *(const bf16x8*)qp; qf[1] = *(const bf16x8*)(qp + 32); }
  f32x4 o[NDB];
#pragma unroll
  for (int db = 0; db < NDB; ++db) o[db] = (f32x4){0.f, 0.f, 0.f, 0.f};
  float m = NEGBIG, lsum = 0.f;
  f32x4 rk[NCH][2], rv[NCH][2];
  auto load_tile = [&](int t) {
    if (t < ncache) {
#pragma unroll
      for (int i = 0; i < NCH; ++i) { const int id = tid + 512 * i, row = id / CPR, ch = id % CPR; const size_t off = (size_t)(b * PAST + t * 64 + row) * A.cld + ccol + ch * 8;
        rk[i][0] = *(const f32x4*)(A.ck + off); rk[i][1] = *(const f32x4*)(A.ck + off + 4); rv[i][0] = *(const f32x4*)(A.cv + off); rv[i][1] = *(const f32x4*)(A.cv + off + 4); }
    } else {
      const int r0 = s0 + (tlo + t - ncache) * 64;
#pragma unroll
      for (int i = 0; i < NCH; ++i) { const int id = tid + 512 * i, row = id / CPR, ch = id % CPR; const bf16_t* rp = A.QKV + (size_t)(r0 + row) * A.ld + ch * 8;
        rk[i][0] = *(const f32x4*)(rp + kcol); rv[i][0] = *(const f32x4*)(rp + vcol); }
    }
  };
  auto write_tile = [&](int t, int buf) {
    LAS unsigned char* Kb = lds + OFF_K + buf * KBUF; LAS unsigned char* Vb = lds + OFF_V + buf * VBUF;
#pragma unroll
    for (int i = 0; i < NCH; ++i) { const int id = tid + 512 * i, row = id / CPR, ch = id % CPR;
      const int pch = KW == 64 ? (ch ^ ((row >> 1) & 7)) : (ch ^ (row & 15));
      u32x4 kq, vq;
      if (t < ncache) {
        kq.x = pk_bf16(rk[i][0].x, rk[i][0].y); kq.y = pk_bf16(rk[i][0].z, rk[i][0].w); kq.z = pk_bf16(rk[i][1].x, rk[i][1].y); kq.w = pk_bf16(rk[i][1].z, rk[i][1].w);
        vq.x = pk_bf16(rv[i][0].x, rv[i][0].y); vq.y = pk_bf16(rv[i][0].z, rv[i][0].w); vq.z = pk_bf16(rv[i][1].x, rv[i][1].y); vq.w = pk_bf16(rv[i][1].z, rv[i][1].w);
      } else { kq = __builtin_bit_cast(u32x4, rk[i][0]); vq = __builtin_bit_cast(u32x4, rv[i][0]); }
      *(LAS u32x4*)(Kb + row * KROWB + pch * 16) = kq; *(LAS u32x4*)(Vb + row * VROWB + ch * 16) = vq; }
  };
  load_tile(0); write_tile(0, 0); __syncthreads();
  for (int t = 0; t < NT; ++t) {
    const int cur = t & 1;
    if (t + 1 < NT) load_tile(t + 1);
    const LAS unsigned char* Kb = lds + OFF_K + cur * KBUF; const LAS unsigned char* Vb = lds + OFF_V + cur * VBUF;
    f32x4 s[4];
#pragma unroll
    for (int kb = 0; kb < 4; ++kb) { s[kb] = (f32x4){0.f, 0.f, 0.f, 0.f};
#pragma unroll
      for (int ks = 0; ks < 2; ++ks) { const int row = 16 * kb + c, ch = map * 8 + 4 * ks + g, pch = KW == 64 ? (ch ^ ((row >> 1) & 7)) : (ch ^ (row & 15));
        const bf16x8 kf = *(const LAS bf16x8*)(Kb + row * KROWB + pch * 16);
        s[kb] = __builtin_amdgcn_mfma_f32_16x16x32_bf16(kf, qf[ks], s[kb], 0, 0, 0); } }
    const bool band = (MODE == 1) && lat && (t >= ncache); const int tb = (tlo + t - ncache) * 64;
    float mx = NEGBIG;
#pragma unroll
    for (int kb = 0; kb < 4; ++kb)
#pragma unroll
      for (int r = 0; r < 4; ++r) { float v = s[kb][r] * SC;
        if (band) { const int dlt = qpos - (tb + 16 * kb + 4 * g + r); if (dlt > 128 || dlt < -128) v = NEGBIG; }
        s[kb][r] = v; mx = fmaxf(mx, v); }
    mx = fmaxf(mx, __shfl_xor(mx, 16)); mx = fmaxf(mx, __shfl_xor(mx, 32));
    const float mn = fmaxf(m, mx), alpha = __builtin_amdgcn_exp2f(m - mn); m = mn;
    float ps = 0.f;
#pragma unroll
    for (int kb = 0; kb < 4; ++kb)
#pragma unroll
      for (int r = 0; r < 4; ++r) { const float p = __builtin_amdgcn_exp2f(s[kb][r] - mn); s[kb][r] = p; ps += p; }
    lsum = lsum * alpha + ps;
#pragma unroll
    for (int db = 0; db < NDB; ++db) o[db] = o[db] * alpha;
    bf16x8 pf[2];
#pragma unroll
    for (int ks = 0; ks < 2; ++ks) { u32x4 pk; pk.x = pk_bf16(s[2 * ks][0], s[2 * ks][1]); pk.y = pk_bf16(s[2 * ks][2], s[2 * ks][3]); pk.z = pk_bf16(s[2 * ks + 1][0], s[2 * ks + 1][1]); pk.w = pk_bf16(s[2 * ks + 1][2], s[2 * ks + 1][3]);
      pf[ks] = __builtin_bit_cast(bf16x8, pk); }
#pragma unroll
    for (int db = 0; db < NDB; ++db)
#pragma unroll
      for (int ks = 0; ks < 2; ++ks) { const LAS unsigned char* vp = Vb + (32 * ks + 4 * g + (c >> 2)) * VROWB + 32 * db + 8 * (c & 3);
        const s16x4 lo = tr_read(vp), hi = tr_read(vp + 16 * VROWB);
        const bf16x8 vt = (bf16x8){lo[0], lo[1], lo[2], lo[3], hi[0], hi[1], hi[2], hi[3]};
        o[db] = __builtin_amdgcn_mfma_f32_16x16x32_bf16(vt, pf[ks], o[db], 0, 0, 0); }
    if (t + 1 < NT) write_tile(t + 1, cur ^ 1);
    __syncthreads();
  }
  lsum += __shfl_xor(lsum, 16); lsum += __shfl_xor(lsum, 32);
  if (MODE == 1) lsum += __builtin_amdgcn_exp2f(A.sink[hh * 4 + (wave >> 1)] * LOG2E - m);
  const float rl = 1.0f / lsum;
  if (MODE != 2) {
    bf16_t* op = A.O + (size_t)(s0 + qpos) * D + hcol + 4 * g;
#pragma unroll
    for (int db = 0; db < NDB; ++db) { u32x2 pk; pk.x = pk_bf16(o[db][0] * rl, o[db][1] * rl); pk.y = pk_bf16(o[db][2] * rl, o[db][3] * rl); *(u32x2*)(op + 16 * db) = pk; }
  } else {
    LAS float* comb = (LAS float*)(lds + OFF_COMB);
    const int row = (wave & 3) * 16 + c;
    if (map == 1) {
#pragma unroll
      for (int db = 0; db < NDB; ++db) *(LAS f32x4*)(comb + row * 132 + 16 * db + 4 * g) = o[db] * rl;
    }
    __syncthreads();
    if (map == 0) {
      float ss = 0.f;
#pragma unroll
      for (int db = 0; db < NDB; ++db) { const f32x4 o2 = *(const LAS f32x4*)(comb + row * 132 + 16 * db + 4 * g); o[db] = o[db] * rl - lam * o2;
        ss += (o[db][0] * o[db][0] + o[db][1] * o[db][1]) + (o[db][2] * o[db][2] + o[db][3] * o[db][3]); }
      ss += __shfl_xor(ss, 16); ss += __shfl_xor(ss, 32);
      const float rs = (1.0f - A.lam_init) / sqrtf(ss / 128.0f + EPS);
      bf16_t* op = A.O + (size_t)(s0 + qpos) * D + hh * 128 + 4 * g;
#pragma unroll
      for (int db = 0; db < NDB; ++db) { const f32x4 sg = *(const f32x4*)(A.sub_g + 16 * db + 4 * g); u32x2 pk; pk.x = pk_bf16(o[db][0] * rs * sg.x, o[db][1] * rs * sg.y); pk.y = pk_bf16(o[db][2] * rs * sg.z, o[db][3] * rs * sg.w);
        *(u32x2*)(op + 16 * db) = pk; }
    }
    __syncthreads();
  }
}

template <int MODE>
__device__ __forceinline__ void phase(const Args& A, LAS unsigned char* lds) {
  constexpr int NH = MODE == 2 ? 8 : 4, RPU = MODE == 2 ? 64 : 32, CPS_L = DEC_SEQ / RPU, CPS_C = SEQ / RPU, NLAT = DEC_BATCH * NH * CPS_L, NCTX = BATCH * NH * CPS_C;
  float lam = 0.f;
  if (MODE == 2) { const int lane = opaque_i((int)threadIdx.x) & 63; const float d1 = wave_sum(A.lq1[lane] * A.lk1[lane]), d2 = wave_sum(A.lq2[lane] * A.lk2[lane]); lam = expf(d1) - expf(d2) + A.lam_init; }
  for (int u = (int)blockIdx.x; u < NLAT; u += (int)gridDim.x) unit<MODE>(A, true, u / (NH * CPS_L), (u / CPS_L) % NH, u % CPS_L, lam, lds);
  for (int u = (int)blockIdx.x; u < NCTX; u += (int)gridDim.x) unit<MODE>(A, false, u / (NH * CPS_C), (u / CPS_C) % NH, u % CPS_C, lam, lds);
}
}
#endif


#ifndef HOST_EMU
#define XB_TMO      128
#define XB_XCNT(j)  (256  + 64 * (j))
#define XB_XSUB(j)  (1280 + 64 * (j))
#define XB_XGEN(j)  (2304 + 64 * (j))
#define XB_TOP      3328
#define XB_TOPGEN   3392
#define XCD_BAR_WORDS 3456
#define XB_SPIN_CAP (1u << 18)

__device__ __forceinline__ unsigned xb_ld(unsigned* p)              { return __hip_atomic_load(p, __ATOMIC_RELAXED, __HIP_MEMORY_SCOPE_AGENT); }
__device__ __forceinline__ unsigned xb_add(unsigned* p, unsigned v) { return __hip_atomic_fetch_add(p, v, __ATOMIC_RELAXED, __HIP_MEMORY_SCOPE_AGENT); }
__device__ __forceinline__ unsigned xb_xcc_id() { return (unsigned)__builtin_amdgcn_s_getreg((3 << 11) | 20) & 0xFu; }
#define XB_SPIN(cond, bar) do { unsigned _sp = 0; while (cond) { __builtin_amdgcn_s_sleep(1); \
    if ((++_sp & 255u) == 0u) { if (xb_ld(&(bar)[XB_TMO])) break; if (_sp > XB_SPIN_CAP) { atomicAdd(&(bar)[XB_TMO], 1u); break; } } } } while (0)

struct XcdBarrier {
    unsigned* bar; unsigned x;
    volatile LAS unsigned* st;
};

__device__ __forceinline__ XcdBarrier xcd_barrier_post(unsigned* bar, volatile LAS unsigned* st) {
    XcdBarrier b; b.bar = bar; b.x = xb_xcc_id(); b.st = st;
    if (threadIdx.x == 0) (void)xb_add(&bar[XB_XCNT(b.x)], 1u);
    return b;
}
__device__ __forceinline__ void xcd_barrier_complete(unsigned* bar, unsigned x, unsigned& nloc, unsigned& nx) {
    const unsigned G = gridDim.x * gridDim.y * gridDim.z;
    unsigned sum, cnt, mine, sp = 0u;
    for (;;) {
        sum = 0u; cnt = 0u; mine = 0u;
#pragma unroll
        for (unsigned j = 0; j < 16; ++j) { const unsigned c = xb_ld(&bar[XB_XCNT(j)]); sum += c; cnt += (c > 0u) ? 1u : 0u; mine = (j == x) ? c : mine; }
        if (sum == G) break;
        __builtin_amdgcn_s_sleep(1);
        if ((++sp & 255u) == 0u) { if (xb_ld(&bar[XB_TMO])) break; if (sp > XB_SPIN_CAP) { atomicAdd(&bar[XB_TMO], 1u); break; } }
    }
    nloc = mine > 0u ? mine : 1u; nx = cnt > 0u ? cnt : 1u;
}

__device__ __forceinline__ void xcd_barrier(const XcdBarrier& b) {
    asm volatile("s_waitcnt vmcnt(0)" ::: "memory");
    __syncthreads();
    if (threadIdx.x == 0) {
        unsigned* bar = b.bar;
        __builtin_amdgcn_s_waitcnt(0);
        unsigned nloc = b.st[0], nx = b.st[1];
        if (nloc == 0u) { xcd_barrier_complete(bar, b.x, nloc, nx); b.st[0] = nloc; b.st[1] = nx; }
        const unsigned old = xb_add(&bar[XB_XSUB(b.x)], 1u);
        const unsigned gen = old / nloc;
        if (old + 1u == (gen + 1u) * nloc) {
            __builtin_amdgcn_fence(__ATOMIC_RELEASE, "agent");
            asm volatile("s_waitcnt vmcnt(0)" ::: "memory");
            const unsigned og = xb_add(&bar[XB_TOP], 1u);
            const unsigned tg = og / nx;
            if (og + 1u == (tg + 1u) * nx) xb_add(&bar[XB_TOPGEN], 1u);
            else XB_SPIN(xb_ld(&bar[XB_TOPGEN]) == tg, bar);
            __builtin_amdgcn_fence(__ATOMIC_ACQUIRE, "agent");
            xb_add(&bar[XB_XGEN(b.x)], 1u);
            asm volatile("s_waitcnt vmcnt(0)" ::: "memory");
        } else {
            XB_SPIN(xb_ld(&bar[XB_XGEN(b.x)]) == gen, bar);
            __builtin_amdgcn_fence(__ATOMIC_ACQUIRE, "agent");
            asm volatile("s_waitcnt vmcnt(0)" ::: "memory");
        }
    }
    __syncthreads();
}
#endif

#ifndef HOST_EMU
constexpr int LDS_BYTES = 147456;
#ifndef FAST_PRO
#define FAST_PRO 1
#endif
#ifndef FAST_NORM
#define FAST_NORM 1
#endif
#ifndef FAST_POOL
#define FAST_POOL 1
#endif
#ifndef FAST_QKPOST
#define FAST_QKPOST 1
#endif
#ifndef FAST_CONV
#define FAST_CONV 1
#endif
#ifndef FAST_ATTN
#define FAST_ATTN 1
#endif
#ifndef REP_GEMM
#define REP_GEMM 0
#endif
#ifndef REP_ATTN
#define REP_ATTN 0
#endif
#ifndef REP_ELEM
#define REP_ELEM 0
#endif
#ifndef REP_PRO
#define REP_PRO 0
#endif
#ifndef REP_SYNC
#define REP_SYNC 0
#endif
#ifndef USE_CG_SYNC
#define USE_CG_SYNC 0
#endif
__global__ void __launch_bounds__(512, 2) mega(Params P) {
  extern __shared__ __attribute__((aligned(16))) unsigned char lds_raw[];
  cg::grid_group grid = cg::this_grid();
  PG8_LAS unsigned char* lds = (PG8_LAS unsigned char*)lds_raw;
  const Ctx c = make_ctx(P);
  volatile LAS unsigned* MISC = (volatile LAS unsigned*)((LAS unsigned char*)lds_raw + 131072 + 320);
  if (threadIdx.x < 32) MISC[threadIdx.x] = 0u;
  __syncthreads();
  (void)xcd_barrier_post((unsigned*)(P.ws + WS_CTL), MISC + 8);
#define BAR_NOW() do { XcdBarrier bar_; bar_.bar = (unsigned*)(P.ws + WS_CTL); bar_.x = xb_xcc_id(); bar_.st = (volatile LAS unsigned*)((LAS unsigned char*)lds_raw + 131072 + 320) + 8; xcd_barrier(bar_); } while (0)
#define GSYNC() do { if (USE_CG_SYNC) grid.sync(); else BAR_NOW(); if (REP_SYNC) { if (USE_CG_SYNC) grid.sync(); else BAR_NOW(); } } while (0)
#define NAIVE(step) do { naive_step((step), P, c); } while (0)
#define GEMM_RUN(step, rep_) do { GemmDesc g; gemm_desc((step), P, c, g); \
    pg8::Gemm gg{g.A, g.Bt, T, g.N, g.K, g.lda, g.ldb, g.a_pn_step}; pg8::StaticOrder S; S.init(T, g.N, (int)gridDim.x, (int)blockIdx.x); \
    if (g.res) { pg8::EpiRes E{(rep_) == 0 ? c.X() : (float*)(g.K == DFF ? c.Ub() : c.Gb()), MODl, g.gate_chunk, g.colscale}; pg8::gemm_phase<pg8::EpiRes, pg8::StaticOrder, true, true>(lds, gg, S, E); } \
    else { pg8::EpiBf16<0> E{g.C, g.ldc, nullptr, 0, 0, 1.f}; pg8::gemm_phase<pg8::EpiBf16<0>, pg8::StaticOrder, true, true>(lds, gg, S, E); } } while (0)
#define GEMM_STEP(step) do { GEMM_RUN(step, 0); if (REP_GEMM) { __syncthreads(); GEMM_RUN(step, 1); } } while (0)
  if (FAST_PRO) { for (int rep_ = 0; rep_ < 1 + REP_PRO; ++rep_) ph_prologue(P, c, (LAS unsigned char*)lds_raw); GSYNC(); }
  else { NAIVE(0); GSYNC(); NAIVE(1); GSYNC(); NAIVE(2); GSYNC(); }
  for (int l = 0; l < 4; ++l) {
    const int s0 = N_PRE + l * STEPS_PER_LAYER;
    const float* MODl = c.MOD() + (size_t)l * NCOND * MODW;
    if (FAST_NORM) { for (int rep_ = 0; rep_ < 1 + REP_ELEM; ++rep_) ph_norm(c.X(), P.in[I_N1G] + l * D, MODl, 0, 1, c.Hb()); GSYNC(); }
    else { NAIVE(s0 + 0); GSYNC(); NAIVE(s0 + 1); GSYNC(); }
    if (l == 0) {
      if (FAST_POOL) { for (int rep_ = 0; rep_ < 1 + REP_ELEM; ++rep_) ph_pool(c.Hb(), c.PDb()); } else NAIVE(s0 + 2);
      GSYNC();
    } else {
      GEMM_STEP(s0 + 2); GSYNC();
      if (FAST_QKPOST) {
        if (l == 2) ph_qkpost(c.QKVb(), 3072, 16, 16, 16, 1024, 2048, P.in[I_DQN], P.in[I_DKN], c.ROPE(), c.o_dk(), c.o_dv());
        else ph_qkpost(c.QKVb(), 1536, 16, 4, 4, 1024, 1280, P.in[l == 1 ? I_GQN : I_WQN], P.in[l == 1 ? I_GKN : I_WKN], c.ROPE(), l == 1 ? c.o_gk() : c.o_wk(), l == 1 ? c.o_gv() : c.o_wv());
      } else NAIVE(s0 + 3);
      GSYNC();
      if (FAST_ATTN) {
        const float lam_init = 0.8f - 0.6f * expf(-0.3f * (float)l);
        for (int rep_ = 0; rep_ < 1 + REP_ATTN; ++rep_) {
        if (l == 2) { const att::Args A{c.QKVb(), 3072, 1024, 2048, P.in[I_CDK], P.in[I_CDV], 1024, nullptr, P.in[I_DLQ1], P.in[I_DLK1], P.in[I_DLQ2], P.in[I_DLK2], lam_init, P.in[I_DSUB], c.Ob()};
          att::phase<2>(A, (LAS unsigned char*)lds_raw); }
        else if (l == 1) { const att::Args A{c.QKVb(), 1536, 1024, 1280, P.in[I_CGK], P.in[I_CGV], 256, nullptr, nullptr, nullptr, nullptr, nullptr, 0.f, nullptr, c.Ob()};
          att::phase<0>(A, (LAS unsigned char*)lds_raw); }
        else { const att::Args A{c.QKVb(), 1536, 1024, 1280, P.in[I_CWK], P.in[I_CWV], 256, P.in[I_WSINK], nullptr, nullptr, nullptr, nullptr, 0.f, nullptr, c.Ob()};
          att::phase<1>(A, (LAS unsigned char*)lds_raw); }
        }
        GSYNC();
      } else {
        NAIVE(s0 + 5); GSYNC();
        if (l == 2) { NAIVE(s0 + 6); GSYNC(); }
      }
    }
    GEMM_STEP(s0 + 7); GSYNC();
    if (FAST_NORM) { for (int rep_ = 0; rep_ < 1 + REP_ELEM; ++rep_) ph_norm(c.X(), P.in[I_N2G] + l * D, MODl, 3, 4, c.Hb()); GSYNC(); }
    else { NAIVE(s0 + 8); GSYNC(); NAIVE(s0 + 9); GSYNC(); }
    GEMM_STEP(s0 + 10); GSYNC();
    if (FAST_CONV) { for (int rep_ = 0; rep_ < 1 + REP_ELEM; ++rep_) ph_convgate(c.Ub(), P.in[I_FCW] + (size_t)l * 3 * DFF2, P.in[I_FCB] + (size_t)l * DFF2, c.Gb()); } else NAIVE(s0 + 11);
    GSYNC();
    GEMM_STEP(s0 + 12);
    if (l < 3) GSYNC();
  }
}
#endif

extern "C" void kernel_launch(void* const* d_in, const int* in_sizes, int n_in, void* d_out, int out_size, void* d_ws, size_t ws_size,
                              hipStream_t stream) {
  (void)in_sizes; (void)n_in; (void)out_size;
  Params P{};
  for (int i = 0; i < N_IN; ++i) P.in[i] = (const float*)d_in[i];
  P.out = (float*)d_out; P.ws = (unsigned char*)d_ws;
#ifdef HOST_EMU
  for (int step = 0; step < N_STEPS; ++step) { if (step_is_noop(step)) continue; emu_launch(256, 8, [&] { const Ctx c = make_ctx(P); naive_step(step, P, c); }); }
#else
  static int grid_blocks = 0;
  if (!grid_blocks) {
    if (ws_size < WS_END) { fprintf(stderr, "kernel_launch: workspace too small (%zu < %zu)\n", ws_size, (size_t)WS_END); grid_blocks = -1; return; }
    int dev = 0, cus = 0, per_cu = 0;
    (void)hipGetDevice(&dev);
    (void)hipDeviceGetAttribute(&cus, hipDeviceAttributeMultiprocessorCount, dev);
    (void)hipFuncSetAttribute((const void*)mega, hipFuncAttributeMaxDynamicSharedMemorySize, LDS_BYTES);
    (void)hipOccupancyMaxActiveBlocksPerMultiprocessor(&per_cu, mega, 512, LDS_BYTES);
    if (per_cu < 1) { fprintf(stderr, "kernel_launch: occupancy query says %d blocks per CU\n", per_cu); per_cu = 1; }
    if (per_cu > 1) per_cu = 1;
    grid_blocks = cus * per_cu;
  }
  if (grid_blocks < 0) return;
  if (hipMemsetAsync((char*)d_ws + WS_CTL, 0, CTL_ZERO_BYTES, stream) != hipSuccess) { fprintf(stderr, "kernel_launch: hipMemsetAsync of the control words failed\n"); return; }
  void* args[] = {&P};
  hipError_t e = hipLaunchCooperativeKernel((void*)mega, dim3(grid_blocks), dim3(512), args, LDS_BYTES, stream);
  if (e != hipSuccess) fprintf(stderr, "cooperative launch failed: %s (grid %d)\n", hipGetErrorString(e), grid_blocks);
#endif
}
```

Baseline: 1.499 ms.

## Split-K residual GEMMs with deferred partial slab, fold input copy into epilogue

Adds split-K (default 2) for the residual-output GEMMs. The k-half-0 tile adds its partial into X, while the other half writes a gated partial into a ping-pong fp32 slab that the next norm or residual epilogue folds in. A final pass adds any pending slab. The first residual epilogue and the layer-0 norm read the inputs x_prompt/x_sample directly, removing the initial copy into X. This aims to raise tile-level parallelism for the K-heavy output projections, at the cost of extra fp32 slab traffic. An optional, default-off path fuses the conv-gate into the up-projection GEMM epilogue.

```diff
diff --git a/kernel.hip b/kernel.hip
--- a/kernel.hip
+++ b/kernel.hip
@@ -9,6 +9,9 @@
 
 #ifndef CFG_BATCH
 #define CFG_BATCH 16
+#endif
+#ifndef FUSE_CONV
+#define FUSE_CONV 0
 #endif
 #ifndef CFG_DFF
 #define CFG_DFF 2816
@@ -253,23 +256,24 @@
 typedef short bf16x8 __attribute__((ext_vector_type(8)));
 typedef float f32x4 __attribute__((ext_vector_type(4)));
 typedef unsigned u32x4 __attribute__((ext_vector_type(4)));
+typedef unsigned u32x2v __attribute__((ext_vector_type(2)));
 constexpr int BM = 256, BK = 64, HALF = 128, HTB = HALF * BK * 2  , STAGE_BYTES = 8 * HTB, NXCD = 8, WGM = 8;
 
 __host__ __device__ __forceinline__ int lds_byte(int r, int c) { const int st = (r >> 4) * 2 + (c >> 5), rr = r & 15, cc = c & 31, ob = rr * 64 + cc * 2; return st * 1024 + (ob ^ (((ob >> 9) & 1) << 5)); }
 __host__ __device__ __forceinline__ void stage_rc(int b, int& R, int& C) { const int st = b / 1024, sb = b % 1024, swz = sb ^ (((sb >> 9) & 1) << 5); R = (st >> 1) * 16 + swz / 64; C = (st & 1) * 32 + (swz % 64) / 2; }
 __host__ __device__ __forceinline__ int perm32(int rho) { const int n = rho >> 4, i = rho & 15; return 8 * (i >> 2) + 4 * n + (i & 3); }
 
-struct Unit { int pm, pn; };
-struct Gemm { const bf16_t* A; const bf16_t* Bt; int M, N, K, lda, ldb, a_pn_step; };
+struct Unit { int pm, pn, kh; };
+struct Gemm { const bf16_t* A; const bf16_t* Bt; int M, N, K, lda, ldb, a_pn_step, ksplit; };
 
 struct StaticOrder {
-    int nM, nN, nwg, G, c;
-    __host__ __device__ void init(int M, int N, int G_, int c_) { nM = M / BM; nN = N / BM; nwg = nM * nN; G = G_; c = c_; }
+    int nM, nN, nwg, G, c, ks;
+    __host__ __device__ void init(int M, int N, int G_, int c_, int ks_ = 1) { nM = M / BM; nN = (N / BM) * ks_; nwg = nM * nN; G = G_; c = c_; ks = ks_; }
     __host__ __device__ bool next(int i, Unit& u) const {
         const long L = (long)i * G + c; if (L >= nwg) return false;
         int wgid = (int)L; { const int q = nwg / NXCD, r = nwg % NXCD, xcd = wgid % NXCD, off = wgid / NXCD; wgid = (xcd < r ? xcd * (q + 1) : r * (q + 1) + (xcd - r) * q) + off; }
         const int nig = WGM * nN, gid = wgid / nig, fm = gid * WGM, gsz = (nM - fm) < WGM ? (nM - fm) : WGM;
-        u.pm = fm + ((wgid % nig) % gsz); u.pn = (wgid % nig) / gsz; return true;
+        u.pm = fm + ((wgid % nig) % gsz); const int pv = (wgid % nig) / gsz; u.kh = pv % ks; u.pn = pv / ks; return true;
     }
     __device__ __forceinline__ void a_ready(const Unit&) const {}
     __device__ __forceinline__ void done(const Unit&) const {}
@@ -314,7 +318,7 @@
 
 struct EpiRes {
     static constexpr bool PERM = false, AFTER_DRAIN = false;
-    float* X; const float* MODl; int gate_chunk; const float* colscale;
+    float* X; const float* Xin_c; const float* Xin_l; const float* MODl; int gate_chunk; const float* colscale; const float* pend; float* slab;
     __device__ __forceinline__ void operator()(const f32x4 (&acc)[2][2][4][2], const Unit& u, int wr, int wc, int fr, int fq) const {
         const int row0 = u.pm * BM + wr * 64 + fr, col0 = u.pn * BM + wc * 32 + 4 * fq;
         const int trow = u.pm * BM; const int cond = trow < TCTX ? 0 : 1 + (trow - TCTX) / DEC_SEQ;
@@ -324,29 +328,108 @@
         for (int bj = 0; bj < 2; ++bj)
 #pragma unroll
             for (int n = 0; n < 2; ++n) { gv[bj][n] = *(const f32x4*)(gate + col0 + bj * HALF + n * 16); if (colscale) gv[bj][n] = gv[bj][n] * *(const f32x4*)(colscale + col0 + bj * HALF + n * 16); }
+        if (u.kh == 0) {
+#pragma unroll
+          for (int ai = 0; ai < 2; ++ai)
+#pragma unroll
+            for (int m = 0; m < 4; ++m) { const size_t off = (size_t)(row0 + ai * HALF + m * 16) * D + col0;
+#pragma unroll
+                for (int bj = 0; bj < 2; ++bj)
+#pragma unroll
+                    for (int n = 0; n < 2; ++n) { f32x4* p = (f32x4*)(X + off + bj * HALF + n * 16); f32x4 v = *(const f32x4*)((trow < TCTX ? Xin_c : Xin_l) + off + bj * HALF + n * 16) + gv[bj][n] * acc[ai][bj][m][n];
+                        if (pend) v = v + *(const f32x4*)(pend + off + bj * HALF + n * 16);
+                        *p = v; }
+                asm volatile("" ::: "memory"); }
+        } else {
+#pragma unroll
+          for (int ai = 0; ai < 2; ++ai)
+#pragma unroll
+            for (int m = 0; m < 4; ++m) { const size_t off = (size_t)(row0 + ai * HALF + m * 16) * D + col0;
+#pragma unroll
+                for (int bj = 0; bj < 2; ++bj)
+#pragma unroll
+                    for (int n = 0; n < 2; ++n) *(f32x4*)(slab + off + bj * HALF + n * 16) = gv[bj][n] * acc[ai][bj][m][n]; }
+        }
+    }
+};
+
+struct EpiConv {
+    static constexpr bool PERM = true, AFTER_DRAIN = false;
+    bf16_t* G; const float* cw; const float* cb; float* edgebuf; bf16_t* scr;
+    __device__ __forceinline__ static void unpack8(const u32x4 r, float (&x)[8]) { x[0] = __uint_as_float(r.x << 16); x[1] = __uint_as_float(r.x & 0xffff0000u); x[2] = __uint_as_float(r.y << 16); x[3] = __uint_as_float(r.y & 0xffff0000u);
+        x[4] = __uint_as_float(r.z << 16); x[5] = __uint_as_float(r.z & 0xffff0000u); x[6] = __uint_as_float(r.w << 16); x[7] = __uint_as_float(r.w & 0xffff0000u); }
+    __device__ __forceinline__ void operator()(const f32x4 (&acc)[2][2][4][2], const Unit& u, int wr, int wc, int fr, int fq) const {
 #pragma unroll
         for (int ai = 0; ai < 2; ++ai)
 #pragma unroll
-            for (int m = 0; m < 4; ++m) { float* rowp = X + (size_t)(row0 + ai * HALF + m * 16) * D + col0;
-#pragma unroll
-                for (int bj = 0; bj < 2; ++bj)
-#pragma unroll
-                    for (int n = 0; n < 2; ++n) { f32x4* p = (f32x4*)(rowp + bj * HALF + n * 16); *p = *p + gv[bj][n] * acc[ai][bj][m][n]; }
-                asm volatile("" ::: "memory"); }
+            for (int m = 0; m < 4; ++m) { bf16_t* rowp = scr + (size_t)(ai * HALF + wr * 64 + m * 16 + fr) * 256 + wc * 32 + 8 * fq;
+#pragma unroll
+                for (int bj = 0; bj < 2; ++bj) { const f32x4 v0 = acc[ai][bj][m][0], v1 = acc[ai][bj][m][1];
+                    u32x4 w; w.x = cvt_pk_bf16(v0[0], v0[1]); w.y = cvt_pk_bf16(v0[2], v0[3]); w.z = cvt_pk_bf16(v1[0], v1[1]); w.w = cvt_pk_bf16(v1[2], v1[3]);
+                    *(u32x4*)(rowp + bj * HALF) = w; } }
+        __syncthreads();
+        int tid = threadIdx.x; asm volatile("" : "+v"(tid));
+        const int cg = tid & 15, rc = tid >> 4, r0 = rc * 8;
+        u32x4 raw[2][10];
+#pragma unroll
+        for (int hf = 0; hf < 2; ++hf) { const bf16_t* base = scr + (size_t)r0 * 256 + hf * HALF + 8 * cg;
+            raw[hf][0] = *(const u32x4*)(rc > 0 ? base - 256 : base);
+#pragma unroll
+            for (int k = 0; k < 8; ++k) raw[hf][k + 1] = *(const u32x4*)(base + k * 256);
+            raw[hf][9] = *(const u32x4*)(rc < 31 ? base + 8 * 256 : base); }
+        const int gcol = u.pn * 128 + 8 * cg;
+        float w0[2][8], w1[2][8], w2[2][8], bb[2][8];
+#pragma unroll
+        for (int hf = 0; hf < 2; ++hf) { const int col = hf * DFF + gcol;
+#pragma unroll
+            for (int e = 0; e < 8; e += 4) { const f32x4 a0 = *(const f32x4*)(cw + col + e), a1 = *(const f32x4*)(cw + DFF2 + col + e), a2 = *(const f32x4*)(cw + 2 * DFF2 + col + e), a3 = *(const f32x4*)(cb + col + e);
+#pragma unroll
+                for (int q = 0; q < 4; ++q) { w0[hf][e + q] = a0[q]; w1[hf][e + q] = a1[q]; w2[hf][e + q] = a2[q]; bb[hf][e + q] = a3[q]; } } }
+        if (rc == 0) { raw[0][0] = (u32x4){0u, 0u, 0u, 0u}; raw[1][0] = (u32x4){0u, 0u, 0u, 0u}; }
+        if (rc == 31) { raw[0][9] = (u32x4){0u, 0u, 0u, 0u}; raw[1][9] = (u32x4){0u, 0u, 0u, 0u}; }
+        if (u.pm * BM >= TCTX && (rc == 0 || rc == 31)) {
+            float* eb = edgebuf + ((size_t)((u.pm - TCTX / BM) * (DFF / 128) + u.pn) * 4 + (rc == 0 ? 0 : 2)) * 256 + 8 * cg;
+#pragma unroll
+            for (int hf = 0; hf < 2; ++hf)
+#pragma unroll
+                for (int k = 0; k < 2; ++k) { float x[8]; unpack8(rc == 0 ? raw[hf][1 + k] : raw[hf][7 + k], x);
+                    *(f32x4*)(eb + k * 256 + hf * 128) = (f32x4){x[0], x[1], x[2], x[3]}; *(f32x4*)(eb + k * 256 + hf * 128 + 4) = (f32x4){x[4], x[5], x[6], x[7]}; } }
+        float up[2][8], uc[2][8], un[2][8];
+        unpack8(raw[0][0], up[0]); unpack8(raw[1][0], up[1]); unpack8(raw[0][1], uc[0]); unpack8(raw[1][1], uc[1]);
+        bf16_t* gp = G + (size_t)(u.pm * BM + r0) * DFF + gcol;
+#pragma unroll
+        for (int r = 0; r < 8; ++r) {
+            unpack8(raw[0][r + 2], un[0]); unpack8(raw[1][r + 2], un[1]);
+            u32x4 o; unsigned ow[4];
+#pragma unroll
+            for (int e = 0; e < 8; e += 2) { float y[2];
+#pragma unroll
+                for (int q = 0; q < 2; ++q) { const float a = uc[0][e + q] * w1[0][e + q] + bb[0][e + q] + up[0][e + q] * w0[0][e + q] + un[0][e + q] * w2[0][e + q];
+                    const float b = uc[1][e + q] * w1[1][e + q] + bb[1][e + q] + up[1][e + q] * w0[1][e + q] + un[1][e + q] * w2[1][e + q];
+                    y[q] = a / (1.0f + __expf(-a)) * b; }
+                ow[e >> 1] = cvt_pk_bf16(y[0], y[1]); }
+            o.x = ow[0]; o.y = ow[1]; o.z = ow[2]; o.w = ow[3];
+            *(u32x4*)(gp + (size_t)r * DFF) = o;
+#pragma unroll
+            for (int hf = 0; hf < 2; ++hf)
+#pragma unroll
+                for (int e = 0; e < 8; ++e) { up[hf][e] = uc[hf][e]; uc[hf][e] = un[hf][e]; }
+        }
     }
 };
 
 template <class Epi, class Sched, bool ALIGN_EPI = false, bool SP2 = false>
 __device__ __forceinline__ void gemm_phase(PG8_LAS unsigned char* lds, const Gemm g, const Sched& S, const Epi& E) {
-    const int tid = threadIdx.x, wid = __builtin_amdgcn_readfirstlane(tid >> 6), lane = tid & 63, wr = wid >> 2, wc = wid & 3, fr = lane & 15, fq = lane >> 4;
-    const int K = g.K, nt = K / BK;
+    int tid_ = threadIdx.x; asm volatile("" : "+v"(tid_));
+    const int tid = tid_, wid = __builtin_amdgcn_readfirstlane(tid >> 6), lane = tid & 63, wr = wid >> 2, wc = wid & 3, fr = lane & 15, fq = lane >> 4;
+    const int K = g.K / g.ksplit, nt = K / BK;
     unsigned voffA[2], voffB[2];
 #pragma unroll
     for (int i = 0; i < 2; ++i) { int R, C; stage_rc(tid * 16 + i * 8192, R, C); const int Rb = Epi::PERM ? ((R & ~31) + perm32(R & 31)) : R;
         voffA[i] = (unsigned)(R * g.lda + C) * 2u; voffB[i] = (unsigned)(Rb * g.ldb + C) * 2u; }
     const size_t kstep = (size_t)(BK * 2);
     const size_t hstepA = (size_t)HALF * g.lda * 2, hstepB = (size_t)HALF * g.ldb * 2;
-    const size_t tstepA = 2 * hstepA, tstepB = 2 * hstepB, pnstepA = (size_t)g.a_pn_step * 2;
+    const size_t tstepA = 2 * hstepA, tstepB = 2 * hstepB, pnstepA = (size_t)g.a_pn_step * 2, khstep = (size_t)K * 2;
     const unsigned ldsw = (unsigned)wid * 1024u;
     const int aoff = lds_byte(wr * 64 + fr, fq * 8), boff = lds_byte(wc * 32 + fr, fq * 8);
 #define PG8_SA(b, h) (((b) * 2 + (h)) * HTB)
@@ -373,7 +456,7 @@
 #pragma unroll
                 for (int n = 0; n < 2; ++n) acc[a][b][m][n] = (f32x4){0.f, 0.f, 0.f, 0.f};
     bf16x8 At[4][2], B0[2][2], B1[2][2];
-    const char* cA = (const char*)g.A + (size_t)cur.pm * tstepA + (size_t)cur.pn * pnstepA; const char* cB = (const char*)g.Bt + (size_t)cur.pn * tstepB;
+    const char* cA = (const char*)g.A + (size_t)cur.pm * tstepA + (size_t)cur.pn * pnstepA + (size_t)cur.kh * khstep; const char* cB = (const char*)g.Bt + (size_t)cur.pn * tstepB + (size_t)cur.kh * khstep;
     S.a_ready(cur);
     if constexpr (SP2) {
         PG8_STAGE(PG8_SB(0, 0), cB, voffB); PG8_STAGE(PG8_SB(0, 1), cB + hstepB, voffB); PG8_STAGE(PG8_SA(0, 0), cA, voffA); PG8_STAGE(PG8_SA(0, 1), cA + hstepA, voffA);
@@ -390,7 +473,7 @@
     }
     for (;;) {
         const bool has_next = S.next(ui + 1, nxt);
-        const char* nA = has_next ? (const char*)g.A + (size_t)nxt.pm * tstepA + (size_t)nxt.pn * pnstepA : cA; const char* nB = has_next ? (const char*)g.Bt + (size_t)nxt.pn * tstepB : cB;
+        const char* nA = has_next ? (const char*)g.A + (size_t)nxt.pm * tstepA + (size_t)nxt.pn * pnstepA + (size_t)nxt.kh * khstep : cA; const char* nB = has_next ? (const char*)g.Bt + (size_t)nxt.pn * tstepB + (size_t)nxt.kh * khstep : cB;
         for (int t = 0; t < nt; t += 2) {
             const bool last = (t == nt - 2);
             const char* a1 = cA + (size_t)(t + 1) * kstep;
@@ -461,11 +544,17 @@
        I_POOLW, I_POOLS, I_GQKV, I_GQN, I_GKN, I_GWO, I_DQKV, I_DQN, I_DKN, I_DLQ1, I_DLK1, I_DLQ2, I_DLK2, I_DSUB, I_DWO,
        I_WQKV, I_WQN, I_WKN, I_WSINK, I_WWO, N_IN };
 struct Params { const float* in[N_IN]; float* out; unsigned char* ws; };
+#ifdef HOST_EMU
+static inline const float* pin(const Params& P, int i) { return P.in[i]; }
+#else
+__device__ __forceinline__ const float* pin(const Params& P, int i) { asm volatile("" : "+s"(i)); return P.in[i]; }
+#endif
 
 constexpr size_t MiB = (size_t)1 << 20;
 constexpr size_t WS_CTL = 1 * MiB + 576 * 1024, CTL_ZERO_BYTES = 16384;
+constexpr size_t WS_EDGE = 1 * MiB + 640 * 1024;
 constexpr size_t WS_MOD = 0, WS_RSTD = 1 * MiB, WS_ROPE = 1 * MiB + 256 * 1024;
-constexpr size_t WS_WIN = 2 * MiB;
+constexpr size_t WS_WIN = 3 * MiB;
 constexpr size_t WS_WOUT = WS_WIN + (size_t)4 * DFF2 * D * 2;
 constexpr size_t WS_GQKV = WS_WOUT + (size_t)4 * D * DFF * 2;
 constexpr size_t WS_GWO = WS_GQKV + (size_t)1536 * D * 2, WS_DQKV = WS_GWO + (size_t)D * D * 2, WS_DWO = WS_DQKV + (size_t)3072 * D * 2;
@@ -475,24 +564,31 @@
 constexpr size_t WS_QKV = WS_UB, WS_OB = WS_QKV + (size_t)T * 3072 * 2, WS_PD = WS_QKV;
 constexpr size_t UB_BYTES = ((size_t)T * DFF2 * 2 > (size_t)T * 4096 * 2) ? (size_t)T * DFF2 * 2 : (size_t)T * 4096 * 2;
 constexpr size_t WS_GB = WS_UB + UB_BYTES;
-constexpr size_t WS_END = WS_GB + (size_t)T * DFF * 2;
+constexpr size_t WS_SA = WS_GB + (size_t)T * DFF * 2, WS_SB = WS_SA + (size_t)T * D * 4;
+constexpr size_t WS_END = WS_SB + (size_t)T * D * 4;
 static_assert(WS_END <= 256 * MiB, "d_ws map");
 
 constexpr int STEPS_PER_LAYER = 13, N_PRE = 3, N_STEPS = N_PRE + 4 * STEPS_PER_LAYER;
 
 struct Ctx {
-  float* out; unsigned char* ws;
-  __device__ __forceinline__ float* X() const { return out; }
-  __device__ __forceinline__ float* o_gk() const { return out + (size_t)T * D; }
+  float* out_; unsigned char* ws_;
+#ifdef HOST_EMU
+  float* out_p() const { return out_; } unsigned char* ws_p() const { return ws_; }
+#else
+  __device__ __forceinline__ float* out_p() const { float* p = out_; asm volatile("" : "+s"(p)); return p; }
+  __device__ __forceinline__ unsigned char* ws_p() const { unsigned char* p = ws_; asm volatile("" : "+s"(p)); return p; }
+#endif
+  __device__ __forceinline__ float* X() const { return out_p(); }
+  __device__ __forceinline__ float* o_gk() const { return out_p() + (size_t)T * D; }
   __device__ __forceinline__ float* o_gv() const { return o_gk() + (size_t)TCTX * 256; }
   __device__ __forceinline__ float* o_dk() const { return o_gv() + (size_t)TCTX * 256; }
   __device__ __forceinline__ float* o_dv() const { return o_dk() + (size_t)TCTX * 1024; }
   __device__ __forceinline__ float* o_wk() const { return o_dv() + (size_t)TCTX * 1024; }
   __device__ __forceinline__ float* o_wv() const { return o_wk() + (size_t)TCTX * 256; }
-  __device__ __forceinline__ float* MOD() const { return (float*)(ws + WS_MOD); }
-  __device__ __forceinline__ float* RSTD() const { return (float*)(ws + WS_RSTD); }
-  __device__ __forceinline__ float* ROPE() const { return (float*)(ws + WS_ROPE); }
-  __device__ __forceinline__ bf16_t* bf(size_t off) const { return (bf16_t*)(ws + off); }
+  __device__ __forceinline__ float* MOD() const { return (float*)(ws_p() + WS_MOD); }
+  __device__ __forceinline__ float* RSTD() const { return (float*)(ws_p() + WS_RSTD); }
+  __device__ __forceinline__ float* ROPE() const { return (float*)(ws_p() + WS_ROPE); }
+  __device__ __forceinline__ bf16_t* bf(size_t off) const { return (bf16_t*)(ws_p() + off); }
   __device__ __forceinline__ bf16_t* WinT() const { return bf(WS_WIN); }
   __device__ __forceinline__ bf16_t* WoutT() const { return bf(WS_WOUT); }
   __device__ __forceinline__ bf16_t* GqkvT() const { return bf(WS_GQKV); }
@@ -509,27 +605,30 @@
   __device__ __forceinline__ bf16_t* PDb() const { return bf(WS_PD); }
   __device__ __forceinline__ bf16_t* Gb() const { return bf(WS_GB); }
 };
-__device__ __forceinline__ Ctx make_ctx(const Params& P) { Ctx c; c.out = P.out; c.ws = P.ws; return c; }
-
-struct GemmDesc { const bf16_t* A; int lda, a_pn_step; const bf16_t* Bt; int ldb, N, K; bool res; bf16_t* C; int ldc; int gate_chunk; const float* colscale; };
+__device__ __forceinline__ Ctx make_ctx(const Params& P) { Ctx c; c.out_ = P.out; c.ws_ = P.ws; return c; }
+
+#ifndef KSPLIT
+#define KSPLIT 2
+#endif
+struct GemmDesc { const bf16_t* A; int lda, a_pn_step; const bf16_t* Bt; int ldb, N, K; bool res; bf16_t* C; int ldc; int gate_chunk; const float* colscale; int ksplit; };
 __device__ __forceinline__ bool gemm_desc(int step, const Params& P, const Ctx& c, GemmDesc& g) {
   if (step < N_PRE) return false;
   const int l = (step - N_PRE) / STEPS_PER_LAYER, s = (step - N_PRE) % STEPS_PER_LAYER;
-  g.a_pn_step = 0; g.colscale = nullptr; g.C = nullptr; g.ldc = 0; g.gate_chunk = 0; g.res = false;
+  g.a_pn_step = 0; g.colscale = nullptr; g.C = nullptr; g.ldc = 0; g.gate_chunk = 0; g.res = false; g.ksplit = 1;
   if (s == 2 && l != 0) { const int N = (l == 2) ? 3072 : 1536; g.A = c.Hb(); g.lda = D; g.Bt = c.bf(l == 1 ? WS_GQKV : (l == 2 ? WS_DQKV : WS_WQKV)); g.ldb = D; g.N = N; g.K = D; g.C = c.QKVb(); g.ldc = N; return true; }
   if (s == 7) {
     g.res = true; g.gate_chunk = 2;
-    if (l == 0) { g.A = c.PDb(); g.lda = D; g.a_pn_step = 256; g.Bt = c.PoolT(); g.ldb = 256; g.N = D; g.K = 256; g.colscale = P.in[I_POOLS]; }
-    else { g.A = c.Ob(); g.lda = D; g.Bt = c.bf(l == 1 ? WS_GWO : (l == 2 ? WS_DWO : WS_WWO)); g.ldb = D; g.N = D; g.K = D; }
+    if (l == 0) { g.A = c.PDb(); g.lda = D; g.a_pn_step = 256; g.Bt = c.PoolT(); g.ldb = 256; g.N = D; g.K = 256; g.colscale = pin(P, I_POOLS); }
+    else { g.A = c.Ob(); g.lda = D; g.Bt = c.bf(l == 1 ? WS_GWO : (l == 2 ? WS_DWO : WS_WWO)); g.ldb = D; g.N = D; g.K = D; g.ksplit = KSPLIT; }
     return true;
   }
   if (s == 10) { g.A = c.Hb(); g.lda = D; g.Bt = c.WinT() + (size_t)l * DFF2 * D; g.ldb = D; g.N = DFF2; g.K = D; g.C = c.Ub(); g.ldc = DFF2; return true; }
-  if (s == 12) { g.res = true; g.gate_chunk = 5; g.A = c.Gb(); g.lda = DFF; g.Bt = c.WoutT() + (size_t)l * D * DFF; g.ldb = DFF; g.N = D; g.K = DFF; return true; }
+  if (s == 12) { g.res = true; g.gate_chunk = 5; g.A = c.Gb(); g.lda = DFF; g.Bt = c.WoutT() + (size_t)l * D * DFF; g.ldb = DFF; g.N = D; g.K = DFF; g.ksplit = (DFF % 256 == 0) ? KSPLIT : 1; return true; }
   return false;
 }
 
 __device__ __forceinline__ void naive_step(int step, const Params& P, const Ctx& c) {
-#define IN(i) (P.in[i])
+#define IN(i) (pin(P, (i)))
   if (step == 0) { nk_copy_x(IN(I_XP), IN(I_XS), c.X()); return; }
   if (step == 1) { nk_mod(IN(I_C), IN(I_CCTX), IN(I_WMOD), IN(I_BMOD), c.MOD(), 4); nk_rope_table(c.ROPE()); return; }
   if (step == 2) {
@@ -595,22 +694,24 @@
 __device__ __forceinline__ float bf_lo(unsigned u) { return __uint_as_float(u << 16); }
 __device__ __forceinline__ float bf_hi(unsigned u) { return __uint_as_float(u & 0xffff0000u); }
 __device__ __forceinline__ int opaque_i(int v) { asm volatile("" : "+v"(v)); return v; }
-__device__ __forceinline__ float wave_sum(float v) {
-#pragma unroll
-  for (int o = 1; o < 64; o <<= 1) v += __shfl_xor(v, o);
+__device__ __forceinline__ int opaque_block() { int b = (int)blockIdx.x; asm volatile("" : "+s"(b)); return b; }
+__device__ __forceinline__ float shx(float v, int mask, int lane) { return __int_as_float(__builtin_amdgcn_ds_bpermute((lane ^ mask) << 2, __float_as_int(v))); }
+__device__ __forceinline__ float wave_sum(float v, int lane) {
+#pragma unroll
+  for (int o = 1; o < 64; o <<= 1) v += shx(v, o, lane);
   return v;
 }
 struct WaveId { int lane, wave, gw, ngw; };
-__device__ __forceinline__ WaveId wave_id() { WaveId w; const int tid = opaque_i((int)threadIdx.x); w.lane = tid & 63; w.wave = __builtin_amdgcn_readfirstlane(tid >> 6); w.gw = (int)blockIdx.x * 8 + w.wave; w.ngw = (int)gridDim.x * 8; return w; }
-
-__device__ __forceinline__ void ph_norm(const float* X, const float* g, const float* MODl, int sh_chunk, int sc_chunk, bf16_t* Hb) {
+__device__ __forceinline__ WaveId wave_id() { WaveId w; const int tid = opaque_i((int)threadIdx.x); w.lane = tid & 63; w.wave = __builtin_amdgcn_readfirstlane(tid >> 6); w.gw = opaque_block() * 8 + w.wave; w.ngw = (int)gridDim.x * 8; return w; }
+
+__device__ __forceinline__ void ph_norm(const float* Xc, const float* Xl, const float* pend, const float* g, const float* MODl, int sh_chunk, int sc_chunk, bf16_t* Hb) {
   const WaveId w = wave_id();
   for (int t = w.gw; t < T; t += w.ngw) {
-    const f32x4* xr = (const f32x4*)(X + (size_t)t * D) + w.lane;
+    const f32x4* xr = (const f32x4*)((t < TCTX ? Xc : Xl) + (size_t)t * D) + w.lane;
     f32x4 v[4]; float ss = 0.f;
 #pragma unroll
-    for (int j = 0; j < 4; ++j) { v[j] = xr[64 * j]; ss += (v[j].x * v[j].x + v[j].y * v[j].y) + (v[j].z * v[j].z + v[j].w * v[j].w); }
-    const float rstd = 1.0f / sqrtf(wave_sum(ss) / (float)D + EPS);
+    for (int j = 0; j < 4; ++j) { v[j] = xr[64 * j]; if (pend) v[j] = v[j] + ((const f32x4*)(pend + (size_t)t * D) + w.lane)[64 * j]; ss += (v[j].x * v[j].x + v[j].y * v[j].y) + (v[j].z * v[j].z + v[j].w * v[j].w); }
+    const float rstd = 1.0f / sqrtf(wave_sum(ss, w.lane) / (float)D + EPS);
     const float* m = MODl + (size_t)tok_cond(t) * MODW;
     u32x2* o = (u32x2*)(Hb + (size_t)t * D) + w.lane;
 #pragma unroll
@@ -627,7 +728,7 @@
 __device__ __forceinline__ u32x4 pack8(const float (&y)[8]) { u32x4 r; r.x = pk_bf16(y[0], y[1]); r.y = pk_bf16(y[2], y[3]); r.z = pk_bf16(y[4], y[5]); r.w = pk_bf16(y[6], y[7]); return r; }
 
 __device__ __forceinline__ void ph_pool(const bf16_t* Hb, bf16_t* PDb) {
-  const int tid0 = opaque_i((int)(blockIdx.x * blockDim.x + threadIdx.x)), nth = (int)(gridDim.x * blockDim.x);
+  const int tid0 = (opaque_block() * 512 + opaque_i((int)threadIdx.x)), nth = (int)(gridDim.x * blockDim.x);
   for (int i = tid0; i < T * 128; i += nth) {
     const int t = i >> 7, c8 = i & 127, g = c8 >> 5, wdw = 2 << g; int s0, L; tok_seq(t, s0, L);
     const int pos = t - s0; int lo = pos - wdw / 2, hi = pos - wdw / 2 + wdw; lo = lo < 0 ? 0 : lo; hi = hi > L ? L : hi;
@@ -656,7 +757,7 @@
     float ss = 0.f;
 #pragma unroll
     for (int e = 0; e < 8; ++e) ss += x[e] * x[e];
-    ss += __shfl_xor(ss, 1); ss += __shfl_xor(ss, 2); ss += __shfl_xor(ss, 4);
+    ss += shx(ss, 1, w.lane); ss += shx(ss, 2, w.lane); ss += shx(ss, 4, w.lane);
     const float r = 1.0f / sqrtf(ss / 64.0f + EPS);
     const float* wp = (kind == 1 ? kn : qn) + 8 * j; const f32x4 w0 = *(const f32x4*)wp, w1 = *(const f32x4*)(wp + 4);
     y[0] = x[0] * r * w0.x; y[1] = x[1] * r * w0.y; y[2] = x[2] * r * w0.z; y[3] = x[3] * r * w0.w;
@@ -666,7 +767,7 @@
       const bool x2side = (j & 2) != 0;
 #pragma unroll
       for (int e2 = 0; e2 < 4; ++e2) { const f32x4 cs = tb[e2];
-        const float p0 = __shfl_xor(y[2 * e2], 2), p1 = __shfl_xor(y[2 * e2 + 1], 2);
+        const float p0 = shx(y[2 * e2], 2, w.lane), p1 = shx(y[2 * e2 + 1], 2, w.lane);
         y[2 * e2] = x2side ? y[2 * e2] * cs.x + p0 * cs.y : y[2 * e2] * cs.x - p0 * cs.y;
         y[2 * e2 + 1] = x2side ? y[2 * e2 + 1] * cs.z + p1 * cs.w : y[2 * e2 + 1] * cs.z - p1 * cs.w; }
     }
@@ -679,33 +780,34 @@
 }
 
 __device__ __forceinline__ void ph_convgate(const bf16_t* U, const float* cw, const float* cb, bf16_t* G) {
-  constexpr int NCG = DFF / 8;
-  const int tid0 = opaque_i((int)(blockIdx.x * blockDim.x + threadIdx.x)), nth = (int)(gridDim.x * blockDim.x);
-  for (int i = tid0; i < (T / 16) * NCG; i += nth) {
-    const int rc = i / NCG, cg = i - rc * NCG, r0 = rc * 16; int s0, L; tok_seq(r0, s0, L); const int pos0 = r0 - s0;
-    float w0[2][8], w1[2][8], w2[2][8], bb[2][8];
-#pragma unroll
-    for (int hf = 0; hf < 2; ++hf) { const int col = hf * DFF + 8 * cg;
-#pragma unroll
-      for (int e = 0; e < 8; ++e) { w0[hf][e] = cw[col + e]; w1[hf][e] = cw[DFF2 + col + e]; w2[hf][e] = cw[2 * DFF2 + col + e]; bb[hf][e] = cb[col + e]; } }
-    float up[2][8], uc[2][8], un[2][8];
+  constexpr int NCG = DFF / 8, RC = 8;
+  const int tid0 = (opaque_block() * 512 + opaque_i((int)threadIdx.x)), nth = (int)(gridDim.x * blockDim.x);
+  for (int i = tid0; i < (T / RC) * NCG; i += nth) {
+    const int rc = i / NCG, cg = i - rc * NCG, r0 = rc * RC; int s0, L; tok_seq(r0, s0, L); const int pos0 = r0 - s0;
+    const bool has_prev = pos0 > 0, has_next = pos0 + RC < L;
+    u32x4 raw[2][RC + 2];
 #pragma unroll
     for (int hf = 0; hf < 2; ++hf) {
       const bf16_t* base = U + (size_t)r0 * DFF2 + hf * DFF + 8 * cg;
-      if (pos0 > 0) unpack8(*(const u32x4*)(base - DFF2), up[hf]); else {
-#pragma unroll
-        for (int e = 0; e < 8; ++e) up[hf][e] = 0.f; }
-      unpack8(*(const u32x4*)base, uc[hf]);
-    }
-    for (int r = 0; r < 16; ++r) {
-      const bool has_next = pos0 + r + 1 < L;
-#pragma unroll
-      for (int hf = 0; hf < 2; ++hf) {
-        const bf16_t* nx = U + (size_t)(r0 + r + 1) * DFF2 + hf * DFF + 8 * cg;
-        if (has_next) unpack8(*(const u32x4*)nx, un[hf]); else {
-#pragma unroll
-          for (int e = 0; e < 8; ++e) un[hf][e] = 0.f; }
-      }
+      raw[hf][0] = *(const u32x4*)(has_prev ? base - DFF2 : base);
+#pragma unroll
+      for (int k = 0; k < RC; ++k) raw[hf][k + 1] = *(const u32x4*)(base + (size_t)k * DFF2);
+      raw[hf][RC + 1] = *(const u32x4*)(has_next ? base + (size_t)RC * DFF2 : base);
+    }
+    float w0[2][8], w1[2][8], w2[2][8], bb[2][8];
+#pragma unroll
+    for (int hf = 0; hf < 2; ++hf) { const int col = hf * DFF + 8 * cg;
+#pragma unroll
+      for (int e = 0; e < 8; e += 4) { const f32x4 a0 = *(const f32x4*)(cw + col + e), a1 = *(const f32x4*)(cw + DFF2 + col + e), a2 = *(const f32x4*)(cw + 2 * DFF2 + col + e), a3 = *(const f32x4*)(cb + col + e);
+#pragma unroll
+        for (int q = 0; q < 4; ++q) { w0[hf][e + q] = a0[q]; w1[hf][e + q] = a1[q]; w2[hf][e + q] = a2[q]; bb[hf][e + q] = a3[q]; } } }
+    if (!has_prev) { raw[0][0] = (u32x4){0u, 0u, 0u, 0u}; raw[1][0] = (u32x4){0u, 0u, 0u, 0u}; }
+    if (!has_next) { raw[0][RC + 1] = (u32x4){0u, 0u, 0u, 0u}; raw[1][RC + 1] = (u32x4){0u, 0u, 0u, 0u}; }
+    float up[2][8], uc[2][8], un[2][8];
+    unpack8(raw[0][0], up[0]); unpack8(raw[1][0], up[1]); unpack8(raw[0][1], uc[0]); unpack8(raw[1][1], uc[1]);
+#pragma unroll
+    for (int r = 0; r < RC; ++r) {
+      unpack8(raw[0][r + 2], un[0]); unpack8(raw[1][r + 2], un[1]);
       float y[8];
 #pragma unroll
       for (int e = 0; e < 8; ++e) {
@@ -722,8 +824,26 @@
   }
 }
 
-__device__ __forceinline__ void transpose_item(const float* W, int K, int N, bf16_t* WT, LAS float* scr, int item, int lane) {
+
+__device__ __forceinline__ void ph_conv_fixup(const float* edgebuf, const float* cw, const float* cb, bf16_t* G) {
+  const int tid0 = (opaque_block() * 512 + opaque_i((int)threadIdx.x)), nth = (int)(gridDim.x * blockDim.x);
+  for (int i = tid0; i < 6 * DFF; i += nth) {
+    const int sm = i / DFF, f = i - sm * DFF, tu = (sm / 3) * 4 + (sm % 3), pn = f >> 7, cc = f & 127;
+    const float* eu = edgebuf + ((size_t)(tu * (DFF / 128) + pn) * 4) * 256 + cc; const float* el = edgebuf + ((size_t)((tu + 1) * (DFF / 128) + pn) * 4) * 256 + cc;
+    float o[2][2];
+#pragma unroll
+    for (int bj = 0; bj < 2; ++bj) { const int col = bj * DFF + f; const float w0 = cw[col], w1 = cw[DFF2 + col], w2 = cw[2 * DFF2 + col], bb = cb[col];
+      const float u254 = eu[2 * 256 + bj * 128], u255 = eu[3 * 256 + bj * 128], l0 = el[0 * 256 + bj * 128], l1 = el[1 * 256 + bj * 128];
+      o[0][bj] = u255 * w1 + bb + u254 * w0 + l0 * w2; o[1][bj] = l0 * w1 + bb + u255 * w0 + l1 * w2; }
+    const int rowU = TCTX + (tu + 1) * 256 - 1;
+    G[(size_t)rowU * DFF + f] = (bf16_t)(pk_bf16(o[0][0] / (1.0f + __expf(-o[0][0])) * o[0][1], 0.f) & 0xffffu);
+    G[(size_t)(rowU + 1) * DFF + f] = (bf16_t)(pk_bf16(o[1][0] / (1.0f + __expf(-o[1][0])) * o[1][1], 0.f) & 0xffffu);
+  }
+}
+
+__device__ __forceinline__ void transpose_item(const float* W, int K, int N, bf16_t* WT, LAS float* scr, int item, int lane, bool pair_ab = false) {
   const int nblk = N / 32, kb = item / nblk, nb = item % nblk, k0 = 64 * kb, n0 = 32 * nb;
+  int r0 = n0; if (pair_ab) { const int half = n0 >= DFF ? 1 : 0, np = n0 - half * DFF; r0 = 256 * (np / 128) + 128 * half + np % 128; }
 #pragma unroll 8
   for (int i = 0; i < 32; ++i) { const int kk = 2 * i + (lane >> 5); scr[kk * 33 + (lane & 31)] = W[(size_t)(k0 + kk) * N + n0 + (lane & 31)]; }
   asm volatile("s_waitcnt lgkmcnt(0)" ::: "memory");
@@ -731,7 +851,7 @@
 #pragma unroll
   for (int j = 0; j < 4; ++j) { const int n = (lane >> 3) + 8 * j; const LAS float* sp = scr + (8 * c) * 33 + n;
     u32x4 o; o.x = pk_bf16(sp[0 * 33], sp[1 * 33]); o.y = pk_bf16(sp[2 * 33], sp[3 * 33]); o.z = pk_bf16(sp[4 * 33], sp[5 * 33]); o.w = pk_bf16(sp[6 * 33], sp[7 * 33]);
-    *(u32x4*)(WT + (size_t)(n0 + n) * K + k0 + 8 * c) = o; }
+    *(u32x4*)(WT + (size_t)(r0 + n) * K + k0 + 8 * c) = o; }
   asm volatile("s_waitcnt lgkmcnt(0)" ::: "memory");
 }
 
@@ -740,34 +860,29 @@
   {
     LAS float* S = (LAS float*)lds;
     LAS float* red = (LAS float*)(lds + 12288);
-    for (int i = tid; i < 3 * D; i += 512) { const int cd = i / D, k = i - cd * D; const float v = cd == 0 ? P.in[I_CCTX][k] : P.in[I_C][(cd - 1) * D + k]; S[i] = v / (1.0f + expf(-v)); }
+    for (int i = tid; i < 3 * D; i += 512) { const int cd = i / D, k = i - cd * D; const float v = cd == 0 ? pin(P, I_CCTX)[k] : pin(P, I_C)[(cd - 1) * D + k]; S[i] = v / (1.0f + expf(-v)); }
     __syncthreads();
-    for (int item = (int)blockIdx.x; item < 4 * 48; item += (int)gridDim.x) {
+    for (int item = opaque_block(); item < 4 * 48; item += (int)gridDim.x) {
       const int l = item / 48, n0 = (item % 48) * 128, h = w.lane >> 5, n4 = w.lane & 31;
-      const float* W = P.in[I_WMOD] + (size_t)l * D * MODW + n0 + 4 * n4;
+      const float* W = pin(P, I_WMOD) + (size_t)l * D * MODW + n0 + 4 * n4;
       f32x4 acc[3] = {{0.f, 0.f, 0.f, 0.f}, {0.f, 0.f, 0.f, 0.f}, {0.f, 0.f, 0.f, 0.f}};
 #pragma unroll 8
       for (int i = 0; i < 64; ++i) { const int k = 128 * w.wave + 2 * i + h; const f32x4 wv = *(const f32x4*)(W + (size_t)k * MODW);
         acc[0] += S[k] * wv; acc[1] += S[D + k] * wv; acc[2] += S[2 * D + k] * wv; }
 #pragma unroll
-      for (int cd = 0; cd < 3; ++cd) { acc[cd].x += __shfl_xor(acc[cd].x, 32); acc[cd].y += __shfl_xor(acc[cd].y, 32); acc[cd].z += __shfl_xor(acc[cd].z, 32); acc[cd].w += __shfl_xor(acc[cd].w, 32); }
+      for (int cd = 0; cd < 3; ++cd) { acc[cd].x += shx(acc[cd].x, 32, w.lane); acc[cd].y += shx(acc[cd].y, 32, w.lane); acc[cd].z += shx(acc[cd].z, 32, w.lane); acc[cd].w += shx(acc[cd].w, 32, w.lane); }
       if (h == 0) {
 #pragma unroll
         for (int cd = 0; cd < 3; ++cd) *(LAS f32x4*)(red + (w.wave * 3 + cd) * 128 + 4 * n4) = acc[cd]; }
       __syncthreads();
-      if (tid < 384) { const int cd = tid >> 7, nn = tid & 127; float sum = P.in[I_BMOD][(size_t)l * MODW + n0 + nn];
+      if (tid < 384) { const int cd = tid >> 7, nn = tid & 127; float sum = pin(P, I_BMOD)[(size_t)l * MODW + n0 + nn];
 #pragma unroll
         for (int ww = 0; ww < 8; ++ww) sum += red[(ww * 3 + cd) * 128 + nn];
         c.MOD()[((size_t)l * NCOND + cd) * MODW + n0 + nn] = sum; }
       __syncthreads();
     }
   }
-  for (int t = w.gw; t < T; t += w.ngw) {
-    const f32x4* src = (const f32x4*)(t < TCTX ? P.in[I_XP] + (size_t)t * D : P.in[I_XS] + (size_t)(t - TCTX) * D) + w.lane; f32x4* dst = (f32x4*)(c.X() + (size_t)t * D) + w.lane;
-#pragma unroll
-    for (int j = 0; j < 4; ++j) dst[64 * j] = src[64 * j];
-  }
-  for (int i = (int)blockIdx.x * 512 + tid; i < DEC_SEQ * 32; i += (int)gridDim.x * 512) {
+  for (int i = opaque_block() * 512 + tid; i < DEC_SEQ * 32; i += (int)gridDim.x * 512) {
     const int pos = i / 32, a = (i / 16) % 2, f = i % 16;
     const float inv = powf(10000.0f, -(float)(2 * f) / 32.0f), ang = (a == 0 ? (float)(pos / 64) : (float)(pos % 64)) * inv;
     c.ROPE()[2 * i] = cosf(ang); c.ROPE()[2 * i + 1] = sinf(ang);
@@ -779,15 +894,15 @@
     constexpr int NITEMS = 4 * I_IN + 4 * I_OUT + 2 * I_Q15 + I_Q30 + 3 * I_O + 4 * I_P;
     for (int it = w.gw; it < NITEMS; it += w.ngw) {
       int r = it;
-      if (r < 4 * I_IN) { const int l = r / I_IN; transpose_item(P.in[I_FWIN] + (size_t)l * D * DFF2, D, DFF2, c.WinT() + (size_t)l * DFF2 * D, scr, r % I_IN, w.lane); continue; } r -= 4 * I_IN;
-      if (r < 4 * I_OUT) { const int l = r / I_OUT; transpose_item(P.in[I_FWOUT] + (size_t)l * DFF * D, DFF, D, c.WoutT() + (size_t)l * D * DFF, scr, r % I_OUT, w.lane); continue; } r -= 4 * I_OUT;
-      if (r < I_Q15) { transpose_item(P.in[I_GQKV], D, 1536, c.GqkvT(), scr, r, w.lane); continue; } r -= I_Q15;
-      if (r < I_Q15) { transpose_item(P.in[I_WQKV], D, 1536, c.WqkvT(), scr, r, w.lane); continue; } r -= I_Q15;
-      if (r < I_Q30) { transpose_item(P.in[I_DQKV], D, 3072, c.DqkvT(), scr, r, w.lane); continue; } r -= I_Q30;
-      if (r < I_O) { transpose_item(P.in[I_GWO], D, D, c.GwoT(), scr, r, w.lane); continue; } r -= I_O;
-      if (r < I_O) { transpose_item(P.in[I_DWO], D, D, c.DwoT(), scr, r, w.lane); continue; } r -= I_O;
-      if (r < I_O) { transpose_item(P.in[I_WWO], D, D, c.WwoT(), scr, r, w.lane); continue; } r -= I_O;
-      { const int g = r / I_P; transpose_item(P.in[I_POOLW] + g * 256 * 256, 256, 256, c.PoolT() + g * 256 * 256, scr, r % I_P, w.lane); }
+      if (r < 4 * I_IN) { const int l = r / I_IN; transpose_item(pin(P, I_FWIN) + (size_t)l * D * DFF2, D, DFF2, c.WinT() + (size_t)l * DFF2 * D, scr, r % I_IN, w.lane, FUSE_CONV != 0); continue; } r -= 4 * I_IN;
+      if (r < 4 * I_OUT) { const int l = r / I_OUT; transpose_item(pin(P, I_FWOUT) + (size_t)l * DFF * D, DFF, D, c.WoutT() + (size_t)l * D * DFF, scr, r % I_OUT, w.lane); continue; } r -= 4 * I_OUT;
+      if (r < I_Q15) { transpose_item(pin(P, I_GQKV), D, 1536, c.GqkvT(), scr, r, w.lane); continue; } r -= I_Q15;
+      if (r < I_Q15) { transpose_item(pin(P, I_WQKV), D, 1536, c.WqkvT(), scr, r, w.lane); continue; } r -= I_Q15;
+      if (r < I_Q30) { transpose_item(pin(P, I_DQKV), D, 3072, c.DqkvT(), scr, r, w.lane); continue; } r -= I_Q30;
+      if (r < I_O) { transpose_item(pin(P, I_GWO), D, D, c.GwoT(), scr, r, w.lane); continue; } r -= I_O;
+      if (r < I_O) { transpose_item(pin(P, I_DWO), D, D, c.DwoT(), scr, r, w.lane); continue; } r -= I_O;
+      if (r < I_O) { transpose_item(pin(P, I_WWO), D, D, c.WwoT(), scr, r, w.lane); continue; } r -= I_O;
+      { const int g = r / I_P; transpose_item(pin(P, I_POOLW) + g * 256 * 256, 256, 256, c.PoolT() + g * 256 * 256, scr, r % I_P, w.lane); }
     }
   }
   __syncthreads();
@@ -872,7 +987,7 @@
       for (int r = 0; r < 4; ++r) { float v = s[kb][r] * SC;
         if (band) { const int dlt = qpos - (tb + 16 * kb + 4 * g + r); if (dlt > 128 || dlt < -128) v = NEGBIG; }
         s[kb][r] = v; mx = fmaxf(mx, v); }
-    mx = fmaxf(mx, __shfl_xor(mx, 16)); mx = fmaxf(mx, __shfl_xor(mx, 32));
+    mx = fmaxf(mx, shx(mx, 16, lane)); mx = fmaxf(mx, shx(mx, 32, lane));
     const float mn = fmaxf(m, mx), alpha = __builtin_amdgcn_exp2f(m - mn); m = mn;
     float ps = 0.f;
 #pragma unroll
@@ -896,7 +1011,7 @@
     if (t + 1 < NT) write_tile(t + 1, cur ^ 1);
     __syncthreads();
   }
-  lsum += __shfl_xor(lsum, 16); lsum += __shfl_xor(lsum, 32);
+  lsum += shx(lsum, 16, lane); lsum += shx(lsum, 32, lane);
   if (MODE == 1) lsum += __builtin_amdgcn_exp2f(A.sink[hh * 4 + (wave >> 1)] * LOG2E - m);
   const float rl = 1.0f / lsum;
   if (MODE != 2) {
@@ -916,7 +1031,7 @@
 #pragma unroll
       for (int db = 0; db < NDB; ++db) { const f32x4 o2 = *(const LAS f32x4*)(comb + row * 132 + 16 * db + 4 * g); o[db] = o[db] * rl - lam * o2;
         ss += (o[db][0] * o[db][0] + o[db][1] * o[db][1]) + (o[db][2] * o[db][2] + o[db][3] * o[db][3]); }
-      ss += __shfl_xor(ss, 16); ss += __shfl_xor(ss, 32);
+      ss += shx(ss, 16, lane); ss += shx(ss, 32, lane);
       const float rs = (1.0f - A.lam_init) / sqrtf(ss / 128.0f + EPS);
       bf16_t* op = A.O + (size_t)(s0 + qpos) * D + hh * 128 + 4 * g;
 #pragma unroll
@@ -931,9 +1046,9 @@
 __device__ __forceinline__ void phase(const Args& A, LAS unsigned char* lds) {
   constexpr int NH = MODE == 2 ? 8 : 4, RPU = MODE == 2 ? 64 : 32, CPS_L = DEC_SEQ / RPU, CPS_C = SEQ / RPU, NLAT = DEC_BATCH * NH * CPS_L, NCTX = BATCH * NH * CPS_C;
   float lam = 0.f;
-  if (MODE == 2) { const int lane = opaque_i((int)threadIdx.x) & 63; const float d1 = wave_sum(A.lq1[lane] * A.lk1[lane]), d2 = wave_sum(A.lq2[lane] * A.lk2[lane]); lam = expf(d1) - expf(d2) + A.lam_init; }
-  for (int u = (int)blockIdx.x; u < NLAT; u += (int)gridDim.x) unit<MODE>(A, true, u / (NH * CPS_L), (u / CPS_L) % NH, u % CPS_L, lam, lds);
-  for (int u = (int)blockIdx.x; u < NCTX; u += (int)gridDim.x) unit<MODE>(A, false, u / (NH * CPS_C), (u / CPS_C) % NH, u % CPS_C, lam, lds);
+  if (MODE == 2) { const int lane = opaque_i((int)threadIdx.x) & 63; const float d1 = wave_sum(A.lq1[lane] * A.lk1[lane], lane), d2 = wave_sum(A.lq2[lane] * A.lk2[lane], lane); lam = expf(d1) - expf(d2) + A.lam_init; }
+  for (int u = opaque_block(); u < NLAT; u += (int)gridDim.x) unit<MODE>(A, true, u / (NH * CPS_L), (u / CPS_L) % NH, u % CPS_L, lam, lds);
+  for (int u = opaque_block(); u < NCTX; u += (int)gridDim.x) unit<MODE>(A, false, u / (NH * CPS_C), (u / CPS_C) % NH, u % CPS_C, lam, lds);
 }
 }
 #endif
@@ -1055,21 +1170,26 @@
   volatile LAS unsigned* MISC = (volatile LAS unsigned*)((LAS unsigned char*)lds_raw + 131072 + 320);
   if (threadIdx.x < 32) MISC[threadIdx.x] = 0u;
   __syncthreads();
-  (void)xcd_barrier_post((unsigned*)(P.ws + WS_CTL), MISC + 8);
-#define BAR_NOW() do { XcdBarrier bar_; bar_.bar = (unsigned*)(P.ws + WS_CTL); bar_.x = xb_xcc_id(); bar_.st = (volatile LAS unsigned*)((LAS unsigned char*)lds_raw + 131072 + 320) + 8; xcd_barrier(bar_); } while (0)
+  { unsigned* b0_ = (unsigned*)(P.ws + WS_CTL); asm volatile("" : "+s"(b0_)); (void)xcd_barrier_post(b0_, MISC + 8); }
+#define BAR_NOW() do { XcdBarrier bar_; { unsigned* b0_ = (unsigned*)(P.ws + WS_CTL); asm volatile("" : "+s"(b0_)); bar_.bar = b0_; } bar_.x = xb_xcc_id(); bar_.st = (volatile LAS unsigned*)((LAS unsigned char*)lds_raw + 131072 + 320) + 8; xcd_barrier(bar_); } while (0)
 #define GSYNC() do { if (USE_CG_SYNC) grid.sync(); else BAR_NOW(); if (REP_SYNC) { if (USE_CG_SYNC) grid.sync(); else BAR_NOW(); } } while (0)
 #define NAIVE(step) do { naive_step((step), P, c); } while (0)
 #define GEMM_RUN(step, rep_) do { GemmDesc g; gemm_desc((step), P, c, g); \
-    pg8::Gemm gg{g.A, g.Bt, T, g.N, g.K, g.lda, g.ldb, g.a_pn_step}; pg8::StaticOrder S; S.init(T, g.N, (int)gridDim.x, (int)blockIdx.x); \
-    if (g.res) { pg8::EpiRes E{(rep_) == 0 ? c.X() : (float*)(g.K == DFF ? c.Ub() : c.Gb()), MODl, g.gate_chunk, g.colscale}; pg8::gemm_phase<pg8::EpiRes, pg8::StaticOrder, true, true>(lds, gg, S, E); } \
+    pg8::Gemm gg{g.A, g.Bt, T, g.N, g.K, g.lda, g.ldb, g.a_pn_step, g.ksplit}; pg8::StaticOrder S; S.init(T, g.N, (int)gridDim.x, opaque_block(), g.ksplit); \
+    if (g.res) { float* slab_ = (float*)(c.ws_p() + (pend == (const float*)(c.ws_p() + WS_SA) ? WS_SB : WS_SA)); \
+      float* xw_ = (rep_) == 0 ? c.X() : (float*)(g.K == DFF ? c.Ub() : c.Gb()); const bool first_ = ((step) == N_PRE + 7); \
+      pg8::EpiRes E{xw_, first_ ? pin(P, I_XP) : (const float*)xw_, first_ ? pin(P, I_XS) - (size_t)TCTX * D : (const float*)xw_, MODl, g.gate_chunk, g.colscale, pend, slab_}; pg8::gemm_phase<pg8::EpiRes, pg8::StaticOrder, true, true>(lds, gg, S, E); \
+      if ((rep_) == 0) pend = g.ksplit > 1 ? (const float*)slab_ : nullptr; } \
     else { pg8::EpiBf16<0> E{g.C, g.ldc, nullptr, 0, 0, 1.f}; pg8::gemm_phase<pg8::EpiBf16<0>, pg8::StaticOrder, true, true>(lds, gg, S, E); } } while (0)
 #define GEMM_STEP(step) do { GEMM_RUN(step, 0); if (REP_GEMM) { __syncthreads(); GEMM_RUN(step, 1); } } while (0)
+  const float* pend = nullptr;
   if (FAST_PRO) { for (int rep_ = 0; rep_ < 1 + REP_PRO; ++rep_) ph_prologue(P, c, (LAS unsigned char*)lds_raw); GSYNC(); }
   else { NAIVE(0); GSYNC(); NAIVE(1); GSYNC(); NAIVE(2); GSYNC(); }
+#pragma unroll 1
   for (int l = 0; l < 4; ++l) {
     const int s0 = N_PRE + l * STEPS_PER_LAYER;
     const float* MODl = c.MOD() + (size_t)l * NCOND * MODW;
-    if (FAST_NORM) { for (int rep_ = 0; rep_ < 1 + REP_ELEM; ++rep_) ph_norm(c.X(), P.in[I_N1G] + l * D, MODl, 0, 1, c.Hb()); GSYNC(); }
+    if (FAST_NORM) { for (int rep_ = 0; rep_ < 1 + REP_ELEM; ++rep_) ph_norm(l == 0 ? pin(P, I_XP) : (const float*)c.X(), l == 0 ? pin(P, I_XS) - (size_t)TCTX * D : (const float*)c.X(), pend, pin(P, I_N1G) + l * D, MODl, 0, 1, c.Hb()); GSYNC(); }
     else { NAIVE(s0 + 0); GSYNC(); NAIVE(s0 + 1); GSYNC(); }
     if (l == 0) {
       if (FAST_POOL) { for (int rep_ = 0; rep_ < 1 + REP_ELEM; ++rep_) ph_pool(c.Hb(), c.PDb()); } else NAIVE(s0 + 2);
@@ -1077,18 +1197,18 @@
     } else {
       GEMM_STEP(s0 + 2); GSYNC();
       if (FAST_QKPOST) {
-        if (l == 2) ph_qkpost(c.QKVb(), 3072, 16, 16, 16, 1024, 2048, P.in[I_DQN], P.in[I_DKN], c.ROPE(), c.o_dk(), c.o_dv());
-        else ph_qkpost(c.QKVb(), 1536, 16, 4, 4, 1024, 1280, P.in[l == 1 ? I_GQN : I_WQN], P.in[l == 1 ? I_GKN : I_WKN], c.ROPE(), l == 1 ? c.o_gk() : c.o_wk(), l == 1 ? c.o_gv() : c.o_wv());
+        if (l == 2) ph_qkpost(c.QKVb(), 3072, 16, 16, 16, 1024, 2048, pin(P, I_DQN), pin(P, I_DKN), c.ROPE(), c.o_dk(), c.o_dv());
+        else ph_qkpost(c.QKVb(), 1536, 16, 4, 4, 1024, 1280, pin(P, l == 1 ? I_GQN : I_WQN), pin(P, l == 1 ? I_GKN : I_WKN), c.ROPE(), l == 1 ? c.o_gk() : c.o_wk(), l == 1 ? c.o_gv() : c.o_wv());
       } else NAIVE(s0 + 3);
       GSYNC();
       if (FAST_ATTN) {
         const float lam_init = 0.8f - 0.6f * expf(-0.3f * (float)l);
         for (int rep_ = 0; rep_ < 1 + REP_ATTN; ++rep_) {
-        if (l == 2) { const att::Args A{c.QKVb(), 3072, 1024, 2048, P.in[I_CDK], P.in[I_CDV], 1024, nullptr, P.in[I_DLQ1], P.in[I_DLK1], P.in[I_DLQ2], P.in[I_DLK2], lam_init, P.in[I_DSUB], c.Ob()};
+        if (l == 2) { const att::Args A{c.QKVb(), 3072, 1024, 2048, pin(P, I_CDK), pin(P, I_CDV), 1024, nullptr, pin(P, I_DLQ1), pin(P, I_DLK1), pin(P, I_DLQ2), pin(P, I_DLK2), lam_init, pin(P, I_DSUB), c.Ob()};
           att::phase<2>(A, (LAS unsigned char*)lds_raw); }
-        else if (l == 1) { const att::Args A{c.QKVb(), 1536, 1024, 1280, P.in[I_CGK], P.in[I_CGV], 256, nullptr, nullptr, nullptr, nullptr, nullptr, 0.f, nullptr, c.Ob()};
+        else if (l == 1) { const att::Args A{c.QKVb(), 1536, 1024, 1280, pin(P, I_CGK), pin(P, I_CGV), 256, nullptr, nullptr, nullptr, nullptr, nullptr, 0.f, nullptr, c.Ob()};
           att::phase<0>(A, (LAS unsigned char*)lds_raw); }
-        else { const att::Args A{c.QKVb(), 1536, 1024, 1280, P.in[I_CWK], P.in[I_CWV], 256, P.in[I_WSINK], nullptr, nullptr, nullptr, nullptr, 0.f, nullptr, c.Ob()};
+        else { const att::Args A{c.QKVb(), 1536, 1024, 1280, pin(P, I_CWK), pin(P, I_CWV), 256, pin(P, I_WSINK), nullptr, nullptr, nullptr, nullptr, 0.f, nullptr, c.Ob()};
           att::phase<1>(A, (LAS unsigned char*)lds_raw); }
         }
         GSYNC();
@@ -1098,13 +1218,29 @@
       }
     }
     GEMM_STEP(s0 + 7); GSYNC();
-    if (FAST_NORM) { for (int rep_ = 0; rep_ < 1 + REP_ELEM; ++rep_) ph_norm(c.X(), P.in[I_N2G] + l * D, MODl, 3, 4, c.Hb()); GSYNC(); }
+    if (FAST_NORM) { for (int rep_ = 0; rep_ < 1 + REP_ELEM; ++rep_) ph_norm(c.X(), c.X(), pend, pin(P, I_N2G) + l * D, MODl, 3, 4, c.Hb()); GSYNC(); }
     else { NAIVE(s0 + 8); GSYNC(); NAIVE(s0 + 9); GSYNC(); }
+    if (FUSE_CONV) {
+      GemmDesc g; gemm_desc(s0 + 10, P, c, g);
+      pg8::Gemm gg{g.A, g.Bt, T, g.N, g.K, g.lda, g.ldb, g.a_pn_step, 1}; pg8::StaticOrder S; S.init(T, g.N, (int)gridDim.x, opaque_block(), 1);
+      pg8::EpiConv E{c.Gb(), pin(P, I_FCW) + (size_t)l * 3 * DFF2, pin(P, I_FCB) + (size_t)l * DFF2, (float*)(c.ws_p() + WS_EDGE), c.Ub() + (size_t)opaque_block() * 65536};
+      pg8::gemm_phase<pg8::EpiConv, pg8::StaticOrder, true, true>(lds, gg, S, E);
+      GSYNC();
+      ph_conv_fixup((const float*)(c.ws_p() + WS_EDGE), pin(P, I_FCW) + (size_t)l * 3 * DFF2, pin(P, I_FCB) + (size_t)l * DFF2, c.Gb());
+    } else {
     GEMM_STEP(s0 + 10); GSYNC();
-    if (FAST_CONV) { for (int rep_ = 0; rep_ < 1 + REP_ELEM; ++rep_) ph_convgate(c.Ub(), P.in[I_FCW] + (size_t)l * 3 * DFF2, P.in[I_FCB] + (size_t)l * DFF2, c.Gb()); } else NAIVE(s0 + 11);
+    if (FAST_CONV) { for (int rep_ = 0; rep_ < 1 + REP_ELEM; ++rep_) ph_convgate(c.Ub(), pin(P, I_FCW) + (size_t)l * 3 * DFF2, pin(P, I_FCB) + (size_t)l * DFF2, c.Gb()); } else NAIVE(s0 + 11);
+    }
     GSYNC();
     GEMM_STEP(s0 + 12);
     if (l < 3) GSYNC();
+  }
+  if (pend) {
+    GSYNC();
+    const WaveId w = wave_id();
+    for (int t = w.gw; t < T; t += w.ngw) { f32x4* xr = (f32x4*)(c.X() + (size_t)t * D) + w.lane; const f32x4* pr = (const f32x4*)(pend + (size_t)t * D) + w.lane;
+#pragma unroll
+      for (int j = 0; j < 4; ++j) xr[64 * j] = xr[64 * j] + pr[64 * j]; }
   }
 }
 #endif
```

Result: no change. 1.477 ms (-1.5%).
